# Kernel tuning notes

Measured on AMD Instinct MI355X. Metric: run time of the kernel, lower is better.

## Reference

```python
"""Hybrid streaming encoder layer (chunk-causal, CHUNK=64 frames), one inference step for two request groups sharing the same weights.

Layer (Conformer macaron + Griffin-style parallel gated merge):
  x = x + 0.5 * SwiGLU_1(RMSNorm(x))
  h = RMSNorm(x); u = h @ w_in  (single combined input projection; columns split among
      GLA q/k/v/output-gate/low-rank-forget-gate, SWA q/k/v and the two branch gates)
  A: GLA linear attention (4 heads, dk=128, dv=256, data-dependent low-rank diagonal forget gate),
     per-token causal recurrence evaluated chunkwise; per-head RMSNorm * swish output gate
  B: sliding-window GQA (16 q heads, 4 kv heads, head_dim 64) with QK-norm, T5 relative-position
     bias (32 buckets, one table shared by all layers) and learned per-head attention sinks;
     frame t reads its own chunk and the WINDOW//CHUNK = 2 previous chunks (banded blocks)
  x = x + (sigmoid(g_A) * (o_A @ Wb_A) + sigmoid(g_B) * (o_B @ Wb_B)) @ w_out
  x = x + 0.5 * SwiGLU_2(RMSNorm(x));  x = RMSNorm_final(x)

Inputs:
  x_prompt (BATCH, SEQ, D_MODEL)           first SEQ frames of BATCH new streams, positions 0..SEQ-1
  x_sample (DEC_BATCH, DEC_SEQ, D_MODEL)   next frames of DEC_BATCH running streams, positions PAST_LEN..
  cache_swa_k, cache_swa_v (DEPTH, DEC_BATCH, min(WINDOW, PAST_LEN), SWA_KV_HEADS, SWA_HD)
      newest window K (post QK-norm) / V rows, positions PAST_LEN-min(WINDOW,PAST_LEN)..PAST_LEN-1
  state_gla (DEPTH, DEC_BATCH, GLA_HEADS, GLA_DK, GLA_DV)   GLA recurrent state after PAST_LEN frames
  weights (per-layer ones have a leading DEPTH axis; rel_bias is shared by all layers)

Returns the tuple
  (y_prompt        (BATCH, SEQ, D_MODEL),
   y_sample        (DEC_BATCH, DEC_SEQ, D_MODEL),
   new_k_prompt    (DEPTH, BATCH, min(WINDOW, SEQ), SWA_KV_HEADS, SWA_HD),  last window K rows of the prompt
   new_v_prompt    (DEPTH, BATCH, min(WINDOW, SEQ), SWA_KV_HEADS, SWA_HD),
   new_gla_prompt  (DEPTH, BATCH, GLA_HEADS, GLA_DK, GLA_DV),              GLA state after SEQ frames
   new_k_sample    (DEPTH, DEC_BATCH, DEC_SEQ, SWA_KV_HEADS, SWA_HD),     K rows of the new frames
   new_v_sample    (DEPTH, DEC_BATCH, DEC_SEQ, SWA_KV_HEADS, SWA_HD),
   new_gla_sample  (DEPTH, DEC_BATCH, GLA_HEADS, GLA_DK, GLA_DV))         updated GLA state
"""
import math
import jax, jax.numpy as jnp
from jax import lax
import numpy as np

D_MODEL = 1024
BATCH = 4
SEQ = 4096
DEPTH = 1
DEC_BATCH = 16
DEC_SEQ = 16
PAST_LEN = 2048

CHUNK = 64
GLA_HEADS = 4
GLA_DK = 128
GLA_DV = 256
GLA_RANK = 16
GLA_TAU = 16.0
SWA_HEADS = 16
SWA_KV_HEADS = 4
SWA_HD = 64
SWA_GROUP = SWA_HEADS // SWA_KV_HEADS
WINDOW = 128
WIN_CHUNKS = WINDOW // CHUNK
SWA_KEYS = (WIN_CHUNKS + 1) * CHUNK
N_BUCKETS = 32
MAX_DISTANCE = 128
D_FF = 2816
EPS = 1e-6

GLA_QK = GLA_HEADS * GLA_DK
GLA_V = GLA_HEADS * GLA_DV
SWA_Q = SWA_HEADS * SWA_HD
SWA_KV = SWA_KV_HEADS * SWA_HD
IN_SPLITS = (GLA_QK, GLA_QK, GLA_V, GLA_V, GLA_RANK, SWA_Q, SWA_KV, SWA_KV, D_MODEL, D_MODEL)
IN_WIDTH = 2 * GLA_QK + 2 * GLA_V + GLA_RANK + SWA_Q + 2 * SWA_KV + 2 * D_MODEL


def rms_norm(x, g):
    xf = x.astype(jnp.float32)
    y = xf * lax.rsqrt(jnp.mean(xf * xf, axis=-1, keepdims=True) + EPS)
    return (y * g.astype(jnp.float32)).astype(x.dtype)


def swiglu_ffn(x, w_up, w_down):
    a, b = jnp.split(x @ w_up, 2, axis=-1)
    return (jax.nn.silu(a) * b) @ w_down


def t5_bucket(rel):
    nb = N_BUCKETS // 2
    ret = jnp.where(rel > 0, nb, 0)
    n = jnp.abs(rel)
    max_exact = nb // 2
    nf = jnp.maximum(n, 1).astype(jnp.float32)
    large = max_exact + (jnp.log(nf / max_exact) / math.log(MAX_DISTANCE / max_exact)
                         * (nb - max_exact)).astype(jnp.int32)
    large = jnp.minimum(large, nb - 1)
    return ret + jnp.where(n < max_exact, n, large)


def rel_pos_bias(rel_bias, qpos, kpos):
    bucket = t5_bucket(kpos[None, :] - qpos[:, None])
    b = jnp.transpose(rel_bias[bucket], (2, 0, 1)).astype(jnp.float32)
    return b.reshape(SWA_KV_HEADS, SWA_GROUP, qpos.shape[0], kpos.shape[0])


def window_mask(qpos, kpos):
    qc = (qpos // CHUNK)[..., :, None]
    kc = (kpos // CHUNK)[..., None, :]
    return (kpos[..., None, :] >= 0) & (kc <= qc) & (kc >= qc - WIN_CHUNKS)


def sink_attention(q, k, v, bias, sinks, mask):
    qg = q.reshape(q.shape[:-2] + (SWA_KV_HEADS, SWA_GROUP, SWA_HD))
    s = jnp.einsum('...qkgd,...skd->...kgqs', qg, k).astype(jnp.float32) * (SWA_HD ** -0.5) + bias
    s = jnp.where(mask, s, -jnp.inf)
    sink = sinks.astype(jnp.float32).reshape(SWA_KV_HEADS, SWA_GROUP, 1, 1)
    m = jnp.maximum(jnp.max(s, axis=-1, keepdims=True), sink)
    p = jnp.exp(s - m)
    probs = p / (jnp.sum(p, axis=-1, keepdims=True) + jnp.exp(sink - m))
    out = jnp.einsum('...kgqs,...skd->...qkgd', probs.astype(v.dtype), v)
    return out.reshape(out.shape[:-3] + (SWA_Q,))


def gla_chunk(S, q, k, v, g):
    L = q.shape[1]
    b = jnp.cumsum(g, axis=1)
    inter = jnp.einsum('blhk,bhkv->blhv', q * jnp.exp(b), S)
    causal = jnp.tril(jnp.ones((L, L), dtype=bool))[None, :, :, None, None]
    diff = b[:, :, None] - b[:, None, :]
    decay = jnp.exp(jnp.where(causal, diff, -jnp.inf))
    A = jnp.einsum('bthk,bshk,btshk->btsh', q, k, decay)
    intra = jnp.einsum('btsh,bshv->bthv', A, v)
    b_last = b[:, -1]
    k_dec = k * jnp.exp(b_last[:, None] - b)
    S_new = jnp.exp(b_last)[..., None] * S + jnp.einsum('bshk,bshv->bhkv', k_dec, v)
    return S_new, inter + intra


def mixer_project(h, w_in, gla_w_alpha, gla_b_alpha, q_norm, k_norm):
    lead = h.shape[:-1]
    offs = np.cumsum(IN_SPLITS)[:-1].tolist()
    gq, gk, gv, gr, ga, sq, sk, sv, gate_a, gate_b = jnp.split(h @ w_in, offs, axis=-1)
    f32 = jnp.float32
    q = gq.astype(f32).reshape(lead + (GLA_HEADS, GLA_DK)) * (GLA_DK ** -0.5)
    k = gk.astype(f32).reshape(lead + (GLA_HEADS, GLA_DK))
    v = gv.astype(f32).reshape(lead + (GLA_HEADS, GLA_DV))
    la = (jax.nn.log_sigmoid((ga @ gla_w_alpha + gla_b_alpha).astype(f32)) / GLA_TAU)
    la = la.reshape(lead + (GLA_HEADS, GLA_DK))
    sq = rms_norm(sq.reshape(lead + (SWA_HEADS, SWA_HD)), q_norm)
    sk = rms_norm(sk.reshape(lead + (SWA_KV_HEADS, SWA_HD)), k_norm)
    sv = sv.reshape(lead + (SWA_KV_HEADS, SWA_HD))
    return q, k, v, la, gr, sq, sk, sv, gate_a, gate_b


def mixer_merge(o_gla, gr, o_swa, gate_a, gate_b, gla_head_norm, w_branch, w_out):
    lead = o_swa.shape[:-1]
    o = rms_norm(o_gla, gla_head_norm).reshape(lead + (GLA_V,))
    o = (o * jax.nn.silu(gr.astype(jnp.float32))).astype(o_swa.dtype)
    y_a = o @ w_branch[:GLA_V]
    y_b = o_swa @ w_branch[GLA_V:]
    m = jax.nn.sigmoid(gate_a) * y_a + jax.nn.sigmoid(gate_b) * y_b
    return m @ w_out


def setup_inputs(seed: int = 0) -> dict:
    key = jax.random.key(seed)
    ks = jax.random.split(key, 24)
    f32 = jnp.float32

    def nrm(k, shape, scale):
        return jax.random.normal(k, shape, f32) * scale

    n_cache = min(WINDOW, PAST_LEN)
    return {
        "x_prompt": nrm(ks[0], (BATCH, SEQ, D_MODEL), 1.0),
        "x_sample": nrm(ks[1], (DEC_BATCH, DEC_SEQ, D_MODEL), 1.0),
        "cache_swa_k": nrm(ks[2], (DEPTH, DEC_BATCH, n_cache, SWA_KV_HEADS, SWA_HD), 1.0),
        "cache_swa_v": nrm(ks[3], (DEPTH, DEC_BATCH, n_cache, SWA_KV_HEADS, SWA_HD), 1.0),
        "state_gla": nrm(ks[4], (DEPTH, DEC_BATCH, GLA_HEADS, GLA_DK, GLA_DV), 0.5),
        "ffn1_norm": 1.0 + nrm(ks[5], (DEPTH, D_MODEL), 0.02),
        "ffn1_w_up": nrm(ks[6], (DEPTH, D_MODEL, 2 * D_FF), D_MODEL ** -0.5),
        "ffn1_w_down": nrm(ks[7], (DEPTH, D_FF, D_MODEL), D_FF ** -0.5),
        "mix_norm": 1.0 + nrm(ks[8], (DEPTH, D_MODEL), 0.02),
        "w_in": nrm(ks[9], (DEPTH, D_MODEL, IN_WIDTH), D_MODEL ** -0.5),
        "gla_w_alpha": nrm(ks[10], (DEPTH, GLA_RANK, GLA_QK), GLA_RANK ** -0.5),
        "gla_b_alpha": nrm(ks[11], (DEPTH, GLA_QK), 0.1),
        "gla_head_norm": 1.0 + nrm(ks[12], (DEPTH, GLA_DV), 0.02),
        "q_norm": 1.0 + nrm(ks[13], (DEPTH, SWA_HD), 0.02),
        "k_norm": 1.0 + nrm(ks[14], (DEPTH, SWA_HD), 0.02),
        "attn_sinks": nrm(ks[15], (DEPTH, SWA_HEADS), 0.5),
        "rel_bias": nrm(ks[16], (N_BUCKETS, SWA_HEADS), 0.1),
        "w_branch": nrm(ks[17], (DEPTH, GLA_V + SWA_Q, D_MODEL), GLA_V ** -0.5),
        "w_out": nrm(ks[18], (DEPTH, D_MODEL, D_MODEL), D_MODEL ** -0.5),
        "ffn2_norm": 1.0 + nrm(ks[19], (DEPTH, D_MODEL), 0.02),
        "ffn2_w_up": nrm(ks[20], (DEPTH, D_MODEL, 2 * D_FF), D_MODEL ** -0.5),
        "ffn2_w_down": nrm(ks[21], (DEPTH, D_FF, D_MODEL), D_FF ** -0.5),
        "final_norm": 1.0 + nrm(ks[22], (DEPTH, D_MODEL), 0.02),
    }


def reference(x_prompt, x_sample, cache_swa_k, cache_swa_v, state_gla,
              ffn1_norm, ffn1_w_up, ffn1_w_down, mix_norm, w_in, gla_w_alpha, gla_b_alpha,
              gla_head_norm, q_norm, k_norm, attn_sinks, rel_bias, w_branch, w_out,
              ffn2_norm, ffn2_w_up, ffn2_w_down, final_norm):
    B, S, _ = x_prompt.shape
    NC = S // CHUNK
    DB, L, _ = x_sample.shape
    n_cache = cache_swa_k.shape[2]

    q_loc = jnp.arange(CHUNK)
    k_loc = jnp.arange(SWA_KEYS) - WIN_CHUNKS * CHUNK
    blk = jnp.arange(NC)[:, None] * CHUNK
    mask_p = window_mask(blk + q_loc[None], blk + k_loc[None])[None, :, None, None]
    bias_p = rel_pos_bias(rel_bias, q_loc, k_loc)
    qpos_s = PAST_LEN + jnp.arange(L)
    kpos_s = jnp.concatenate([PAST_LEN - n_cache + jnp.arange(n_cache), qpos_s])
    mask_s = window_mask(qpos_s, kpos_s)
    bias_s = rel_pos_bias(rel_bias, qpos_s, kpos_s)

    def to_chunks(t):
        return jnp.moveaxis(t.reshape((B, NC, CHUNK) + t.shape[2:]), 1, 0)

    def gla_body(state, inp):
        return gla_chunk(state, *inp)

    xp, xs = x_prompt, x_sample
    kp_l, vp_l, sp_l, ks_l, vs_l, ss_l = [], [], [], [], [], []
    for l in range(DEPTH):
        xp = xp + 0.5 * swiglu_ffn(rms_norm(xp, ffn1_norm[l]), ffn1_w_up[l], ffn1_w_down[l])
        xs = xs + 0.5 * swiglu_ffn(rms_norm(xs, ffn1_norm[l]), ffn1_w_up[l], ffn1_w_down[l])

        q, k, v, la, gr, sq, sk, sv, ga, gb = mixer_project(
            rms_norm(xp, mix_norm[l]), w_in[l], gla_w_alpha[l], gla_b_alpha[l], q_norm[l], k_norm[l])
        S0 = jnp.zeros((B, GLA_HEADS, GLA_DK, GLA_DV), jnp.float32)
        S_fin, o_ch = lax.scan(gla_body, S0, (to_chunks(q), to_chunks(k), to_chunks(v), to_chunks(la)))
        o_gla = jnp.moveaxis(o_ch, 0, 1).reshape(B, S, GLA_HEADS, GLA_DV)
        qb = sq.reshape(B, NC, CHUNK, SWA_HEADS, SWA_HD)
        pad = jnp.zeros((B, WIN_CHUNKS, CHUNK, SWA_KV_HEADS, SWA_HD), sk.dtype)
        kpad = jnp.concatenate([pad, sk.reshape(B, NC, CHUNK, SWA_KV_HEADS, SWA_HD)], axis=1)
        vpad = jnp.concatenate([pad, sv.reshape(B, NC, CHUNK, SWA_KV_HEADS, SWA_HD)], axis=1)
        kb = jnp.concatenate([kpad[:, i:i + NC] for i in range(WIN_CHUNKS + 1)], axis=2)
        vb = jnp.concatenate([vpad[:, i:i + NC] for i in range(WIN_CHUNKS + 1)], axis=2)
        o_swa = sink_attention(qb, kb, vb, bias_p, attn_sinks[l], mask_p).reshape(B, S, SWA_Q)
        xp = xp + mixer_merge(o_gla, gr, o_swa, ga, gb, gla_head_norm[l], w_branch[l], w_out[l])
        n_keep = min(WINDOW, S)
        kp_l.append(sk[:, S - n_keep:])
        vp_l.append(sv[:, S - n_keep:])
        sp_l.append(S_fin.astype(state_gla.dtype))

        q, k, v, la, gr, sq, sk, sv, ga, gb = mixer_project(
            rms_norm(xs, mix_norm[l]), w_in[l], gla_w_alpha[l], gla_b_alpha[l], q_norm[l], k_norm[l])
        S_new, o_gla = gla_chunk(state_gla[l].astype(jnp.float32), q, k, v, la)
        k_all = jnp.concatenate([cache_swa_k[l].astype(sk.dtype), sk], axis=1)
        v_all = jnp.concatenate([cache_swa_v[l].astype(sv.dtype), sv], axis=1)
        o_swa = sink_attention(sq, k_all, v_all, bias_s, attn_sinks[l], mask_s)
        xs = xs + mixer_merge(o_gla, gr, o_swa, ga, gb, gla_head_norm[l], w_branch[l], w_out[l])
        ks_l.append(sk)
        vs_l.append(sv)
        ss_l.append(S_new.astype(state_gla.dtype))

        xp = xp + 0.5 * swiglu_ffn(rms_norm(xp, ffn2_norm[l]), ffn2_w_up[l], ffn2_w_down[l])
        xs = xs + 0.5 * swiglu_ffn(rms_norm(xs, ffn2_norm[l]), ffn2_w_up[l], ffn2_w_down[l])
        xp = rms_norm(xp, final_norm[l])
        xs = rms_norm(xs, final_norm[l])

    y_prompt = xp
    y_sample = xs
    new_k_prompt = jnp.stack(kp_l)
    new_v_prompt = jnp.stack(vp_l)
    new_gla_prompt = jnp.stack(sp_l)
    new_k_sample = jnp.stack(ks_l)
    new_v_sample = jnp.stack(vs_l)
    new_gla_sample = jnp.stack(ss_l)
    return (y_prompt, y_sample, new_k_prompt, new_v_prompt, new_gla_prompt, new_k_sample, new_v_sample, new_gla_sample)
```

## Files before the change

### kernel.hip

```cpp
#include <hip/hip_runtime.h>
#include <cstdio>
#include <cstdint>

#define LAS __attribute__((address_space(3)))
typedef unsigned short bf16_t;
typedef short bf16x8 __attribute__((ext_vector_type(8)));
typedef short s16x4 __attribute__((ext_vector_type(4)));
typedef float f32x4 __attribute__((ext_vector_type(4)));
typedef float f32x16 __attribute__((ext_vector_type(16)));
typedef unsigned u32x4 __attribute__((ext_vector_type(4)));
typedef unsigned u32x2 __attribute__((ext_vector_type(2)));
typedef float f32x2_t __attribute__((ext_vector_type(2)));
typedef __bf16 bf16x2_t __attribute__((ext_vector_type(2)));

constexpr int D = 1024, SEQ = 4096, NBATCH = 4, MP = NBATCH * SEQ, DBATCH = 16, DSEQ = 16, MS = DBATCH * DSEQ, M = MP + MS;
constexpr int FF = 2816, NUP = 2 * FF, NIN_V = 27 * 256;
constexpr int NCACHE = 128;
constexpr float EPS = 1e-6f;
constexpr float LOG2E = 1.4426950408889634f;

constexpr size_t MiB = 1u << 20;
constexpr size_t WS_CTL = 0, CTL_ZERO_BYTES = 64 * 1024;
constexpr size_t SSQ_BYTES = (size_t)M * 16 * 4;
constexpr size_t WS_SSQ = 65536, SSQ_STRIDE = SSQ_BYTES;
constexpr size_t WS_GA = WS_SSQ + 4 * SSQ_STRIDE;
constexpr size_t WS_DV = WS_GA + SSQ_BYTES;
constexpr size_t WS_XA = 5 * MiB + 512 * 1024;
constexpr size_t WS_QK = WS_XA + (size_t)M * 1024 * 2;
constexpr size_t WS_V = WS_QK + (size_t)M * 1024 * 2;
constexpr size_t WS_G = WS_V + (size_t)M * 1024 * 2;
constexpr size_t WS_AB = WS_G + (size_t)M * 2048 * 2;
constexpr size_t WS_SKV = WS_AB + (size_t)M * 2048 * 2;
constexpr size_t WS_WDN2 = WS_SKV + (size_t)M * 512 * 2;
constexpr size_t WS_END = WS_WDN2 + (size_t)1024 * FF * 2;
constexpr size_t WS_H = WS_V;
static_assert(WS_DV + 240 * 128 * 4 <= WS_XA && WS_XA + (size_t)M * 1024 * 2 <= WS_QK && WS_END <= 256 * MiB && (WS_GA % 16) == 0 && (WS_DV % 16) == 0 && (WS_WDN2 % 256) == 0, "ws map");
static_assert(WS_H + (size_t)M * FF * 2 <= WS_AB, "hidden overlay");
constexpr size_t OUT_Y = 0, OUT_KP = (size_t)M * D, OUT_VP = OUT_KP + 131072, OUT_GP = OUT_VP + 131072, OUT_KS = OUT_GP + 524288, OUT_VS = OUT_KS + 65536, OUT_GS = OUT_VS + 65536;
constexpr size_t OW_UP1 = 0, OW_DN1 = 11 * MiB, OW_IN = OW_DN1 + 5 * MiB + 512 * 1024, OW_BR = 30 * MiB, OW_OUT = 34 * MiB, OW_UP2 = 36 * MiB, OW_DN2 = 47 * MiB;
constexpr size_t O_DS = 0;
static_assert(OW_IN + (size_t)NIN_V * 1024 * 2 <= OW_BR && OW_DN2 + (size_t)1024 * FF * 2 <= (size_t)M * D * 4 && 240ull * 32768 * 4 <= OW_BR, "out map");

__device__ __forceinline__ unsigned cvtpk(float lo, float hi) { f32x2_t v = {lo, hi}; bf16x2_t b = __builtin_convertvector(v, bf16x2_t); return __builtin_bit_cast(unsigned, b); }
__device__ __forceinline__ float bf2f(unsigned short x) { return __uint_as_float((unsigned)x << 16); }
__device__ __forceinline__ float bflo(unsigned w) { return __uint_as_float(w << 16); }
__device__ __forceinline__ float bfhi(unsigned w) { return __uint_as_float(w & 0xffff0000u); }
__device__ __forceinline__ unsigned short f2bf(float f) { return (unsigned short)(cvtpk(f, 0.f) & 0xffffu); }
__device__ __forceinline__ float fast_exp(float x) { return __builtin_amdgcn_exp2f(x * LOG2E); }
__device__ __forceinline__ float sigmoidf_(float x) { return __builtin_amdgcn_rcpf(1.f + fast_exp(-x)); }
__device__ __forceinline__ float siluf_(float x) { return x * sigmoidf_(x); }
__device__ __forceinline__ int crow(int r, int hi) { return (r & 3) + 8 * (r >> 2) + 4 * hi; }
#if defined(__HIP_DEVICE_COMPILE__)
template <class T> __device__ __forceinline__ LAS T* opq(LAS T* p) { unsigned a = __builtin_bit_cast(unsigned, p); asm volatile("" : "+v"(a)); return __builtin_bit_cast(LAS T*, a); }
template <class T> __device__ __forceinline__ LAS T* opq_after(LAS T* p, float dep) { unsigned a = __builtin_bit_cast(unsigned, p); asm volatile("" : "+v"(a) : "v"(dep)); return __builtin_bit_cast(LAS T*, a); }
#else
template <class T> __device__ __forceinline__ LAS T* opq(LAS T* p) { return p; }
template <class T> __device__ __forceinline__ LAS T* opq_after(LAS T* p, float) { return p; }
#endif
#define LDS_WAIT() asm volatile("s_waitcnt lgkmcnt(0)" ::: "memory")
#define VM_WAIT() asm volatile("s_waitcnt vmcnt(0)" ::: "memory")
#define MFMA32(a, b, c) __builtin_amdgcn_mfma_f32_32x32x16_bf16((a), (b), (c), 0, 0, 0)

__device__ __forceinline__ float row_rstd(const float* ssq, int row) {
    const f32x4* p = (const f32x4*)(ssq + (size_t)row * 16);
    const f32x4 a = p[0], b = p[1], c = p[2], d = p[3];
    const float s = ((a[0] + a[1]) + (a[2] + a[3])) + ((b[0] + b[1]) + (b[2] + b[3])) + ((c[0] + c[1]) + (c[2] + c[3])) + ((d[0] + d[1]) + (d[2] + d[3]));
    return __builtin_amdgcn_rsqf(s * (1.0f / D) + EPS);
}


#define XC_SPIN_CAP (1u << 22)
__device__ __forceinline__ void xchg_rstd(float mine, LAS float* S, int nrows, float* slots, int myslot, int nslots, unsigned* cnt, unsigned need) {
    const int tid = threadIdx.x;
    if (tid < nrows) __hip_atomic_store((unsigned*)(slots + (size_t)tid * 16 + myslot), __float_as_uint(mine), __ATOMIC_RELAXED, __HIP_MEMORY_SCOPE_AGENT);
    asm volatile("s_waitcnt vmcnt(0)" ::: "memory");
    __syncthreads();
    if (tid < 64) {
        if (tid == 0) (void)__hip_atomic_fetch_add(cnt, 1u, __ATOMIC_RELAXED, __HIP_MEMORY_SCOPE_AGENT);
        unsigned sp = 0;
        while ((unsigned)__builtin_amdgcn_readfirstlane(__hip_atomic_load(cnt, __ATOMIC_RELAXED, __HIP_MEMORY_SCOPE_AGENT)) < need) { __builtin_amdgcn_s_sleep(2); if (++sp > XC_SPIN_CAP) break; }
        __builtin_amdgcn_fence(__ATOMIC_ACQUIRE, "agent");
        asm volatile("s_waitcnt vmcnt(0)" ::: "memory");
    }
    __syncthreads();
    if (tid < nrows) {
        float t = 0.f;
        for (int j = 0; j < nslots; ++j) t += __uint_as_float(__hip_atomic_load((unsigned*)(slots + (size_t)tid * 16 + j), __ATOMIC_RELAXED, __HIP_MEMORY_SCOPE_AGENT));
        S[tid] = __builtin_amdgcn_rsqf(t * (1.0f / D) + EPS);
    }
    __syncthreads();
}

namespace pg8 {
constexpr int BM = 256, BK = 64, HALF = 128, HTB = HALF * BK * 2, STAGE_BYTES = 8 * HTB, NXCD = 8, WGM = 4;
__host__ __device__ __forceinline__ int lds_byte(int r, int c) { const int st = (r >> 4) * 2 + (c >> 5), rr = r & 15, cc = c & 31, ob = rr * 64 + cc * 2; return st * 1024 + (ob ^ (((ob >> 9) & 1) << 5)); }
__host__ __device__ __forceinline__ void stage_rc(int b, int& R, int& C) { const int st = b / 1024, sb = b % 1024, swz = sb ^ (((sb >> 9) & 1) << 5); R = (st >> 1) * 16 + swz / 64; C = (st & 1) * 32 + (swz % 64) / 2; }
__host__ __device__ __forceinline__ int perm32(int rho) { const int n = rho >> 4, i = rho & 15; return 8 * (i >> 2) + 4 * n + (i & 3); }

struct Unit { int pm, pn, part, idx; };
struct Gemm { const bf16_t* A; const bf16_t* Bt; int lda, ldb, K; int koff; };

struct Sched {
    int nM, nN, nwg, G, c, psh;
    __device__ __forceinline__ void init(int M_, int N_, int G_, int c_, int psh_) { nM = M_ / BM; nN = N_ / BM; nwg = nM * nN; G = G_; c = c_; psh = psh_; }
    __device__ __forceinline__ bool next(int i, Unit& u) const {
        const long L = (long)(i >> psh) * G + c; if (L >= nwg) return false;
        int wgid = (int)L; { const int q = nwg / NXCD, r = nwg % NXCD, xcd = wgid % NXCD, off = wgid / NXCD; wgid = (xcd < r ? xcd * (q + 1) : r * (q + 1) + (xcd - r) * q) + off; }
        const int nig = WGM * nN, gid = wgid / nig, fm = gid * WGM, gsz = (nM - fm) < WGM ? (nM - fm) : WGM;
        u.pm = fm + ((wgid % nig) % gsz); u.pn = (wgid % nig) / gsz; u.part = i & ((1 << psh) - 1); u.idx = i; return true;
    }
};

typedef f32x4 Acc[2][2][4][2];

template <class Epi>
__device__ __forceinline__ void gemm_phase(LAS unsigned char* lds, const Gemm g, const Sched& S, const Epi& E) {
    const int tid = threadIdx.x, wid = __builtin_amdgcn_readfirstlane(tid >> 6), lane = tid & 63, wr = wid >> 2, wc = wid & 3, fr = lane & 15, fq = lane >> 4;
    const int K = g.K, nt = K / BK;
    unsigned voffA[2], voffB[2];
#pragma unroll
    for (int i = 0; i < 2; ++i) { int R, C; stage_rc(tid * 16 + i * 8192, R, C); const int Rb = (R & ~31) + perm32(R & 31);
        voffA[i] = (unsigned)(R * g.lda + C) * 2u; voffB[i] = (unsigned)(Rb * g.ldb + C) * 2u; }
    const size_t kstep = (size_t)(BK * 2);
    const size_t hstepA = (size_t)HALF * g.lda * 2, hstepB = (size_t)HALF * g.ldb * 2;
    const size_t tstepA = 2 * hstepA, tstepB = 2 * hstepB;
    const unsigned ldsw = (unsigned)wid * 1024u;
    const int aoff = lds_byte(wr * 64 + fr, fq * 8), boff = lds_byte(wc * 32 + fr, fq * 8);
#define PG8_SA(b, h) (((b) * 2 + (h)) * HTB)
#define PG8_SB(b, h) ((4 + (b) * 2 + (h)) * HTB)
#define PG8_STAGE(bufoff, gbase, voff) do { _Pragma("unroll") for (int _i = 0; _i < 2; ++_i) \
        __builtin_amdgcn_global_load_lds((const unsigned*)((const char*)(gbase) + (voff)[_i]), (LAS unsigned*)(lds + (bufoff) + ldsw + _i * 8192), 16, 0, 0); } while (0)
#define PG8_LDA(dst, b, h) do { _Pragma("unroll") for (int m = 0; m < 4; ++m) _Pragma("unroll") for (int k = 0; k < 2; ++k) dst[m][k] = *(const LAS bf16x8*)(lds + PG8_SA(b, h) + aoff + m * 2048 + k * 1024); } while (0)
#define PG8_LDB(dst, b, h) do { _Pragma("unroll") for (int n = 0; n < 2; ++n) _Pragma("unroll") for (int k = 0; k < 2; ++k) dst[n][k] = *(const LAS bf16x8*)(lds + PG8_SB(b, h) + boff + n * 2048 + k * 1024); } while (0)
#define PG8_MMA(ai, bj, At, Bt) do { __builtin_amdgcn_s_setprio(1); _Pragma("unroll") for (int m = 0; m < 4; ++m) _Pragma("unroll") for (int n = 0; n < 2; ++n) _Pragma("unroll") for (int k = 0; k < 2; ++k) \
        acc[ai][bj][m][n] = __builtin_amdgcn_mfma_f32_16x16x32_bf16(Bt[n][k], At[m][k], acc[ai][bj][m][n], 0, 0, 0); __builtin_amdgcn_s_setprio(0); } while (0)
#define PG8_WAIT_V(n) asm volatile("s_waitcnt vmcnt(" #n ")" ::: "memory")
#define PG8_WAIT_L(n) asm volatile("s_waitcnt lgkmcnt(" #n ")" ::: "memory")
#define PG8_BAR __builtin_amdgcn_s_barrier()
#define PG8_SCHED __builtin_amdgcn_sched_barrier(0)
    Unit cur, nxt; int ui = 0;
    if (!S.next(0, cur)) return;
    Acc acc;
#pragma unroll
    for (int a = 0; a < 2; ++a)
#pragma unroll
        for (int b = 0; b < 2; ++b)
#pragma unroll
            for (int m = 0; m < 4; ++m)
#pragma unroll
                for (int n = 0; n < 2; ++n) acc[a][b][m][n] = (f32x4){0.f, 0.f, 0.f, 0.f};
    bf16x8 At[4][2], B0[2][2], B1[2][2];
    const char* cA = (const char*)g.A + (size_t)cur.pm * tstepA + (size_t)cur.part * g.koff * 2; const char* cB = (const char*)g.Bt + (size_t)cur.pn * tstepB + (size_t)cur.part * g.koff * 2;
    PG8_STAGE(PG8_SB(0, 0), cB, voffB); PG8_STAGE(PG8_SB(0, 1), cB + hstepB, voffB); PG8_STAGE(PG8_SA(0, 0), cA, voffA); PG8_STAGE(PG8_SA(0, 1), cA + hstepA, voffA);
    if (wr == 1) PG8_BAR;
    PG8_WAIT_V(2); PG8_BAR;
    PG8_STAGE(PG8_SB(1, 0), cB + kstep, voffB); PG8_STAGE(PG8_SA(1, 0), cA + kstep, voffA); PG8_STAGE(PG8_SB(1, 1), cB + hstepB + kstep, voffB);
    PG8_WAIT_V(6); PG8_BAR;
    for (;;) {
        const bool has_next = S.next(ui + 1, nxt);
        const char* nA = has_next ? (const char*)g.A + (size_t)nxt.pm * tstepA + (size_t)nxt.part * g.koff * 2 : cA; const char* nB = has_next ? (const char*)g.Bt + (size_t)nxt.pn * tstepB + (size_t)nxt.part * g.koff * 2 : cB;
        for (int t = 0; t < nt; t += 2) {
            const bool last = (t == nt - 2);
            const char* a1 = cA + (size_t)(t + 1) * kstep;
            const char* a2 = last ? nA : cA + (size_t)(t + 2) * kstep; const char* b2 = last ? nB : cB + (size_t)(t + 2) * kstep;
            const char* a3 = a2 + kstep; const char* b3 = b2 + kstep;
            PG8_LDB(B0, 0, 0); PG8_LDB(B1, 0, 1); PG8_SCHED; PG8_LDA(At, 0, 0); PG8_STAGE(PG8_SA(1, 1), a1 + hstepA, voffA);
            PG8_WAIT_V(8); PG8_WAIT_L(0); PG8_BAR; PG8_MMA(0, 0, At, B0); PG8_MMA(0, 1, At, B1); PG8_BAR; PG8_SCHED;
            PG8_LDA(At, 0, 1); PG8_STAGE(PG8_SB(0, 0), b2, voffB); PG8_STAGE(PG8_SB(0, 1), b2 + hstepB, voffB); PG8_STAGE(PG8_SA(0, 0), a2, voffA);
            PG8_WAIT_V(8); PG8_WAIT_L(0); PG8_BAR; PG8_MMA(1, 0, At, B0); PG8_MMA(1, 1, At, B1); PG8_BAR; PG8_SCHED;
            PG8_LDB(B0, 1, 0); PG8_LDB(B1, 1, 1); PG8_SCHED; PG8_LDA(At, 1, 0); PG8_STAGE(PG8_SA(0, 1), a2 + hstepA, voffA);
            PG8_WAIT_V(8); PG8_WAIT_L(0); PG8_BAR; PG8_MMA(0, 0, At, B0); PG8_MMA(0, 1, At, B1); PG8_BAR; PG8_SCHED;
            PG8_LDA(At, 1, 1); PG8_STAGE(PG8_SB(1, 0), b3, voffB); PG8_STAGE(PG8_SB(1, 1), b3 + hstepB, voffB); PG8_STAGE(PG8_SA(1, 0), a3, voffA);
            PG8_WAIT_V(8); PG8_WAIT_L(0); PG8_BAR; PG8_MMA(1, 0, At, B0); PG8_MMA(1, 1, At, B1); PG8_BAR; PG8_SCHED;
        }
        if (wr == 0) PG8_BAR;
        if constexpr (!Epi::AFTER_DRAIN) E(acc, cur, wr, wc, fr, fq);
        if (!has_next) break;
        if (!(Epi::KEEP_PART0 && cur.part == 0))
#pragma unroll
        for (int a = 0; a < 2; ++a)
#pragma unroll
            for (int b = 0; b < 2; ++b)
#pragma unroll
                for (int m = 0; m < 4; ++m)
#pragma unroll
                    for (int n = 0; n < 2; ++n) acc[a][b][m][n] = (f32x4){0.f, 0.f, 0.f, 0.f};
        cur = nxt; cA = nA; cB = nB; ++ui;
        if (wr == 1) PG8_BAR;
    }
    PG8_WAIT_V(0);
    PG8_BAR;
    if constexpr (Epi::AFTER_DRAIN) E.fused(acc, cur, wr, wc, fr, fq, lds);
#undef PG8_SA
#undef PG8_SB
#undef PG8_STAGE
#undef PG8_LDA
#undef PG8_LDB
#undef PG8_MMA
#undef PG8_WAIT_V
#undef PG8_WAIT_L
#undef PG8_BAR
#undef PG8_SCHED
}

__device__ __forceinline__ u32x4 pack8(const f32x4 a, const f32x4 b) { u32x4 w; w.x = cvtpk(a[0], a[1]); w.y = cvtpk(a[2], a[3]); w.z = cvtpk(b[0], b[1]); w.w = cvtpk(b[2], b[3]); return w; }
__device__ __forceinline__ void unpack8(const u32x4 w, f32x4& a, f32x4& b) { a = (f32x4){bflo(w.x), bfhi(w.x), bflo(w.y), bfhi(w.y)}; b = (f32x4){bflo(w.z), bfhi(w.z), bflo(w.w), bfhi(w.w)}; }

struct EpiSwiglu {
    static constexpr bool AFTER_DRAIN = false, KEEP_PART0 = false;
    bf16_t* H; const LAS float* rtab;
    __device__ __forceinline__ void operator()(const Acc& acc, const Unit& u, int wr, int wc, int fr, int fq) const {
        const int col0 = u.pn * 128 + wc * 32 + 8 * fq;
        const LAS float* rt = rtab + u.idx * 256 + wr * 64 + fr;
#pragma unroll
        for (int ai = 0; ai < 2; ++ai)
#pragma unroll
            for (int m = 0; m < 4; ++m) {
                const int row = u.pm * BM + ai * HALF + wr * 64 + m * 16 + fr; const float r = rt[ai * HALF + m * 16];
                f32x4 h0, h1;
#pragma unroll
                for (int e = 0; e < 4; ++e) { h0[e] = siluf_(acc[ai][0][m][0][e] * r) * (acc[ai][1][m][0][e] * r); h1[e] = siluf_(acc[ai][0][m][1][e] * r) * (acc[ai][1][m][1][e] * r); }
                *(u32x4*)(H + (size_t)row * FF + col0) = pack8(h0, h1);
            }
    }
};
template <bool BASE_BF16, bool OUT_F32, bool OUT_BF16> struct EpiResidual {
    static constexpr bool AFTER_DRAIN = false, KEEP_PART0 = false;
    static_assert(BASE_BF16, "the residual stream is bf16");
    const void* base; const void* base_s; float* outf; bf16_t* outb; float* ssq; float scale;
    __device__ __forceinline__ void operator()(const Acc& acc, const Unit& u, int wr, int wc, int fr, int fq) const {
        const size_t off0 = (size_t)(u.pm * BM + wr * 64 + fr) * D + u.pn * BM + wc * 32 + 8 * fq;
        u32x4 bw[2][4][2];
#pragma unroll
        for (int ai = 0; ai < 2; ++ai)
#pragma unroll
            for (int m = 0; m < 4; ++m)
#pragma unroll
                for (int bj = 0; bj < 2; ++bj) bw[ai][m][bj] = *(const u32x4*)((const bf16_t*)base + off0 + (size_t)(ai * HALF + m * 16) * D + bj * HALF);
#pragma unroll
        for (int ai = 0; ai < 2; ++ai)
#pragma unroll
            for (int m = 0; m < 4; ++m) {
                const int row = u.pm * BM + ai * HALF + wr * 64 + m * 16 + fr; float s = 0.f;
#pragma unroll
                for (int bj = 0; bj < 2; ++bj) {
                    const size_t off = off0 + (size_t)(ai * HALF + m * 16) * D + bj * HALF;
                    f32x4 b0, b1; unpack8(bw[ai][m][bj], b0, b1);
                    const f32x4 v0 = b0 + acc[ai][bj][m][0] * scale, v1 = b1 + acc[ai][bj][m][1] * scale;
                    s += (v0[0] * v0[0] + v0[1] * v0[1]) + (v0[2] * v0[2] + v0[3] * v0[3]) + (v1[0] * v1[0] + v1[1] * v1[1]) + (v1[2] * v1[2] + v1[3] * v1[3]);
                    if (OUT_F32) { *(f32x4*)(outf + off) = v0; *(f32x4*)(outf + off + 4) = v1; }
                    if (OUT_BF16) *(u32x4*)(outb + off) = pack8(v0, v1);
                }
                s += __shfl_xor(s, 16); s += __shfl_xor(s, 32);
                if (fq == 0) ssq[(size_t)row * 16 + u.pn * 4 + wc] = s;
            }
    }
};
struct EpiIn {
    static constexpr bool AFTER_DRAIN = false, KEEP_PART0 = false;
    bf16_t *QK, *V, *G, *AB, *SKV; float* GA; const LAS float* rtab; const float *qn, *kn; float* out;
#define EPI_IN_ROWS(...) _Pragma("unroll") for (int ai = 0; ai < 2; ++ai) _Pragma("unroll") for (int m = 0; m < 4; ++m) { \
            const int row = u.pm * BM + ai * HALF + wr * 64 + m * 16 + fr; const float r = rt[ai * HALF + m * 16]; f32x4 v[2][2]; \
            _Pragma("unroll") for (int bj = 0; bj < 2; ++bj) _Pragma("unroll") for (int n = 0; n < 2; ++n) v[bj][n] = acc[ai][bj][m][n] * r; \
            __VA_ARGS__ }
    __device__ __forceinline__ void operator()(const Acc& acc, const Unit& u, int wr, int wc, int fr, int fq) const {
        const int pn = u.pn, cpos = wc * 32 + 8 * fq;
        const LAS float* rt = rtab + u.idx * 256 + wr * 64 + fr;
        if (pn >= 18 && pn < 26) {
            EPI_IN_ROWS({
                bf16_t* dst = G + (size_t)row * 2048 + (pn - 18) * 128 + cpos;
                f32x4 r0, r1, s0, s1;
                _Pragma("unroll") for (int e = 0; e < 4; ++e) {
                    const float ea0 = fast_exp(-v[0][0][e]), ea1 = fast_exp(-v[0][1][e]), eb0 = fast_exp(-v[1][0][e]), eb1 = fast_exp(-v[1][1][e]);
                    s0[e] = __builtin_amdgcn_rcpf(1.f + eb0); s1[e] = __builtin_amdgcn_rcpf(1.f + eb1);
                    r0[e] = (1.f + eb0) * __builtin_amdgcn_rcpf(1.f + ea0); r1[e] = (1.f + eb1) * __builtin_amdgcn_rcpf(1.f + ea1);
                }
                *(u32x4*)dst = pack8(r0, r1); *(u32x4*)(dst + 1024) = pack8(s0, s1);
            })
        } else if (pn < 12 || pn == 17) {
            bf16_t* dst0; size_t ld; float sc = 1.f;
            if (pn < 4) { dst0 = QK + pn * 256; ld = 1024; if (pn < 2) sc = 0.08838834764831845f; }
            else if (pn < 8) { dst0 = V + (pn - 4) * 256; ld = 1024; }
            else if (pn < 12) { dst0 = AB + (pn - 8) * 256; ld = 2048; }
            else { dst0 = SKV + 256; ld = 512; }
            EPI_IN_ROWS({
                bf16_t* dst = dst0 + (size_t)row * ld;
                _Pragma("unroll") for (int bj = 0; bj < 2; ++bj) *(u32x4*)(dst + bj * HALF + cpos) = pack8(v[bj][0] * sc, v[bj][1] * sc);
                if (pn == 17) {
                    float* o = nullptr;
                    if (u.pm == 64) o = out + OUT_VS + (size_t)(row - MP) * 256;
                    else if ((u.pm & 15) == 15 && ai == 1) o = out + OUT_VP + (size_t)((row >> 12) * 128 + ((row & 4095) - 3968)) * 256;
                    if (o) {
                        _Pragma("unroll") for (int bj = 0; bj < 2; ++bj) { *(f32x4*)(o + bj * HALF + cpos) = v[bj][0]; *(f32x4*)(o + bj * HALF + cpos + 4) = v[bj][1]; }
                    }
                }
            })
        } else if (pn < 17) {
            f32x4 gq[2][2];
            { const float* gn = pn < 16 ? qn : kn;
              _Pragma("unroll") for (int bj = 0; bj < 2; ++bj) { gq[bj][0] = *(const f32x4*)(gn + bj * 32 + 8 * fq); gq[bj][1] = *(const f32x4*)(gn + bj * 32 + 8 * fq + 4); } }
            const bool isq = pn < 16;
            EPI_IN_ROWS({
                float s = 0.f;
                _Pragma("unroll") for (int bj = 0; bj < 2; ++bj)
                    _Pragma("unroll") for (int n = 0; n < 2; ++n) s += (v[bj][n][0] * v[bj][n][0] + v[bj][n][1] * v[bj][n][1]) + (v[bj][n][2] * v[bj][n][2] + v[bj][n][3] * v[bj][n][3]);
                s += __shfl_xor(s, 16); s += __shfl_xor(s, 32);
                const float hr = __builtin_amdgcn_rsqf(s * (1.0f / 64.0f) + EPS);
                const float sc = isq ? (0.125f * LOG2E) * hr : hr;
                bf16_t* dst = isq ? AB + (size_t)row * 2048 + 1024 + ((pn - 12) * 4 + wc) * 64 : SKV + (size_t)row * 512 + wc * 64;
                float* o = nullptr;
                if (!isq) { if (u.pm == 64) o = out + OUT_KS + (size_t)(row - MP) * 256 + wc * 64;
                            else if ((u.pm & 15) == 15 && ai == 1) o = out + OUT_KP + (size_t)((row >> 12) * 128 + ((row & 4095) - 3968)) * 256 + wc * 64; }
                _Pragma("unroll") for (int bj = 0; bj < 2; ++bj) {
                    const int ch = bj * 32 + 8 * fq;
                    const f32x4 w0 = v[bj][0] * sc * gq[bj][0], w1 = v[bj][1] * sc * gq[bj][1];
                    *(u32x4*)(dst + ch) = pack8(w0, w1);
                    if (o) { *(f32x4*)(o + ch) = w0; *(f32x4*)(o + ch + 4) = w1; }
                }
            })
        } else {
            EPI_IN_ROWS({
                if (wc == 0 && fq < 2) { *(f32x4*)(GA + (size_t)row * 16 + 8 * fq) = v[0][0]; *(f32x4*)(GA + (size_t)row * 16 + 8 * fq + 4) = v[0][1]; }
            })
        }
    }
#undef EPI_IN_ROWS
};
struct EpiMerge {
    static constexpr bool AFTER_DRAIN = false, KEEP_PART0 = true;
    bf16_t* G; bf16_t* Go; int omask;
    __device__ __forceinline__ void operator()(Acc& acc, const Unit& u, int wr, int wc, int fr, int fq) const {
        const size_t off0 = (size_t)(u.pm * BM + wr * 64 + fr) * 2048 + u.pn * BM + wc * 32 + 8 * fq + (u.part ? 1024 : 0);
        u32x4 gw[2][4][2];
#pragma unroll
        for (int ai = 0; ai < 2; ++ai)
#pragma unroll
            for (int m = 0; m < 4; ++m)
#pragma unroll
                for (int bj = 0; bj < 2; ++bj) gw[ai][m][bj] = *(const u32x4*)(G + off0 + (size_t)(ai * HALF + m * 16) * 2048 + bj * HALF);
#pragma unroll
        for (int ai = 0; ai < 2; ++ai)
#pragma unroll
            for (int m = 0; m < 4; ++m) {
                const int row = u.pm * BM + ai * HALF + wr * 64 + m * 16 + fr;
#pragma unroll
                for (int bj = 0; bj < 2; ++bj) {
                    f32x4 a0, a1; unpack8(gw[ai][m][bj], a0, a1);
                    if (u.part == 0) { acc[ai][bj][m][0] *= a0; acc[ai][bj][m][1] *= a1; }
                    else {
                        bf16_t* po = Go + (size_t)(row & omask) * 2048 + u.pn * BM + bj * HALF + wc * 32 + 8 * fq;
                        *(u32x4*)po = pack8(a0 * acc[ai][bj][m][0], a1 * acc[ai][bj][m][1]);
                    }
                }
            }
    }
};
struct EpiFinal {
    static constexpr bool AFTER_DRAIN = true, KEEP_PART0 = false;
    const bf16_t* base; float* out; const float* gain; float* slots; unsigned* cnt; float scale;
    __device__ __forceinline__ void fused(Acc& acc, const Unit& u, int wr, int wc, int fr, int fq, LAS unsigned char* lds) const {
        LAS float* Pw = (LAS float*)lds; LAS float* S = (LAS float*)(lds + 4096);
#pragma unroll
        for (int ai = 0; ai < 2; ++ai)
#pragma unroll
            for (int m = 0; m < 4; ++m) {
                const int rt = ai * HALF + wr * 64 + m * 16 + fr; const int row = u.pm * BM + rt; float s = 0.f;
#pragma unroll
                for (int bj = 0; bj < 2; ++bj) {
                    const size_t off = (size_t)row * D + u.pn * BM + bj * HALF + wc * 32 + 8 * fq;
                    f32x4 b0, b1; unpack8(*(const u32x4*)(base + off), b0, b1);
                    const f32x4 v0 = b0 + acc[ai][bj][m][0] * scale, v1 = b1 + acc[ai][bj][m][1] * scale;
                    acc[ai][bj][m][0] = v0; acc[ai][bj][m][1] = v1;
                    s += (v0[0] * v0[0] + v0[1] * v0[1]) + (v0[2] * v0[2] + v0[3] * v0[3]) + (v1[0] * v1[0] + v1[1] * v1[1]) + (v1[2] * v1[2] + v1[3] * v1[3]);
                }
                s += __shfl_xor(s, 16); s += __shfl_xor(s, 32);
                if (fq == 0) Pw[rt * 4 + wc] = s;
            }
        __syncthreads();
        float mine = 0.f;
        if (threadIdx.x < 256) { const f32x4 p = *(const LAS f32x4*)(Pw + threadIdx.x * 4); mine = (p[0] + p[1]) + (p[2] + p[3]); }
        xchg_rstd(mine, S, 256, slots + (size_t)u.pm * BM * 16, u.pn, 4, cnt + 64 * u.pm, 4u);
        f32x4 gg[2][2];
#pragma unroll
        for (int bj = 0; bj < 2; ++bj) { const int col = u.pn * BM + bj * HALF + wc * 32 + 8 * fq; gg[bj][0] = *(const f32x4*)(gain + col); gg[bj][1] = *(const f32x4*)(gain + col + 4); }
#pragma unroll
        for (int ai = 0; ai < 2; ++ai)
#pragma unroll
            for (int m = 0; m < 4; ++m) {
                const int rt = ai * HALF + wr * 64 + m * 16 + fr; const int row = u.pm * BM + rt; const float rs = S[rt];
#pragma unroll
                for (int bj = 0; bj < 2; ++bj) {
                    const int col = u.pn * BM + bj * HALF + wc * 32 + 8 * fq; const size_t off = (size_t)row * D + col;
                    *(f32x4*)(out + off) = acc[ai][bj][m][0] * rs * gg[bj][0]; *(f32x4*)(out + off + 4) = acc[ai][bj][m][1] * rs * gg[bj][1];
                }
            }
    }
};
}

#define XB_TMO      128
#define XB_XCNT(j)  (256  + 64 * (j))
#define XB_XSUB(j)  (1280 + 64 * (j))
#define XB_XGEN(j)  (2304 + 64 * (j))
#define XB_TOP      3328
#define XB_TOPGEN   3392
#define XCD_BAR_WORDS 3456
#define XB_SPIN_CAP (1u << 20)
__device__ __forceinline__ unsigned xb_ld(unsigned* p)              { return __hip_atomic_load(p, __ATOMIC_RELAXED, __HIP_MEMORY_SCOPE_AGENT); }
__device__ __forceinline__ unsigned xb_add(unsigned* p, unsigned v) { return __hip_atomic_fetch_add(p, v, __ATOMIC_RELAXED, __HIP_MEMORY_SCOPE_AGENT); }
__device__ __forceinline__ unsigned xb_xcc_id() { return (unsigned)__builtin_amdgcn_s_getreg((3 << 11) | 20) & 0xFu; }
#define XB_SPIN(cond, bar) do { unsigned _sp = 0; while (cond) { __builtin_amdgcn_s_sleep(1); \
    if ((++_sp & 255u) == 0u) { if (xb_ld(&(bar)[XB_TMO])) break; if (_sp > XB_SPIN_CAP) { atomicAdd(&(bar)[XB_TMO], 1u); break; } } } } while (0)
struct XcdBarrier { unsigned* bar; unsigned x; volatile LAS unsigned* st; };
__device__ __forceinline__ XcdBarrier xcd_barrier_post(unsigned* bar, volatile LAS unsigned* st) {
    XcdBarrier b; b.bar = bar; b.x = xb_xcc_id(); b.st = st;
    if (threadIdx.x == 0) (void)xb_add(&bar[XB_XCNT(b.x)], 1u);
    return b;
}
__device__ __forceinline__ void xcd_barrier_complete(unsigned* bar, unsigned x, unsigned& nloc, unsigned& nx) {
    const unsigned G = gridDim.x * gridDim.y * gridDim.z;
    unsigned sum, cnt, mine, sp = 0u;
    for (;;) {
        sum = 0u; cnt = 0u; mine = 0u;
#pragma unroll
        for (unsigned j = 0; j < 16; ++j) { const unsigned c = xb_ld(&bar[XB_XCNT(j)]); sum += c; cnt += (c > 0u) ? 1u : 0u; mine = (j == x) ? c : mine; }
        if (sum == G) break;
        __builtin_amdgcn_s_sleep(1);
        if ((++sp & 255u) == 0u) { if (xb_ld(&bar[XB_TMO])) break; if (sp > XB_SPIN_CAP) { atomicAdd(&bar[XB_TMO], 1u); break; } }
    }
    nloc = mine > 0u ? mine : 1u; nx = cnt > 0u ? cnt : 1u;
}
__device__ __forceinline__ void xcd_barrier(const XcdBarrier& b) {
    asm volatile("s_waitcnt vmcnt(0)" ::: "memory");
    __syncthreads();
    if (threadIdx.x == 0) {
        unsigned* bar = b.bar;
        __builtin_amdgcn_s_waitcnt(0);
        unsigned nloc = b.st[0], nx = b.st[1];
        if (nloc == 0u) { xcd_barrier_complete(bar, b.x, nloc, nx); b.st[0] = nloc; b.st[1] = nx; }
        const unsigned old = xb_add(&bar[XB_XSUB(b.x)], 1u);
        const unsigned gen = old / nloc;
        if (old + 1u == (gen + 1u) * nloc) {
            __builtin_amdgcn_fence(__ATOMIC_RELEASE, "agent");
            asm volatile("s_waitcnt vmcnt(0)" ::: "memory");
            const unsigned og = xb_add(&bar[XB_TOP], 1u);
            const unsigned tg = og / nx;
            if (og + 1u == (tg + 1u) * nx) xb_add(&bar[XB_TOPGEN], 1u);
            else XB_SPIN(xb_ld(&bar[XB_TOPGEN]) == tg, bar);
            __builtin_amdgcn_fence(__ATOMIC_ACQUIRE, "agent");
            xb_add(&bar[XB_XGEN(b.x)], 1u);
            asm volatile("s_waitcnt vmcnt(0)" ::: "memory");
        } else {
            XB_SPIN(xb_ld(&bar[XB_XGEN(b.x)]) == gen, bar);
            __builtin_amdgcn_fence(__ATOMIC_ACQUIRE, "agent");
            asm volatile("s_waitcnt vmcnt(0)" ::: "memory");
        }
    }
    __syncthreads();
}

constexpr int NWAVES = 8, NTHREADS = 512;
constexpr int RING_BYTES = 131072;
constexpr int MISC_OFF = RING_BYTES + 320;
constexpr int LDS_BYTES = 147456;

struct Params {
    const float* in[23]; float* out; unsigned char* ws; int ph_lo, ph_hi;
};

__device__ __forceinline__ float wave_sum(float v) {
#pragma unroll
    for (int o = 1; o < 64; o <<= 1) v += __shfl_xor(v, o);
    return v;
}

__device__ __forceinline__ int vgroup_src(int kind, int g, int& cnt) {
    cnt = 32;
    if (kind == 0) return g * 32;
    if (kind == 1) { const int pn = g >> 3, tg = g & 7; return (tg >> 2) * FF + pn * 128 + (tg & 3) * 32; }
    const int tile = g >> 3, tg = g & 7;
    if (tile < 12) return g * 32;
    if (tile < 17) { const int bj = tg >> 2, wc = tg & 3; const int base = tile < 16 ? 3088 + (tile - 12) * 256 : 4112; return base + 64 * wc + 32 * bj; }
    if (tile == 17) return 4368 + tg * 32;
    if (tile < 26) return 4624 + (tg >> 2) * 1024 + (tile - 18) * 128 + (tg & 3) * 32;
    if (tg == 0) { cnt = 16; return 3072; }
    cnt = 0; return 0;
}
struct ConvSet { f32x4 v[8]; f32x4 g0, g1; };
struct ConvJob { const float* W; const float* gain; bf16_t* WT; int K, Norig, kind, kb, g; };
constexpr int G_UP = NUP / 32, G_DN = D / 32, G_IN = NIN_V / 32, G_BR = D / 32;
constexpr int I_UP = (D / 64) * G_UP, I_DN = (FF / 64) * G_DN, I_IN = (D / 64) * G_IN, I_BR = (2048 / 64) * G_BR, I_OUT = (D / 64) * G_BR;
template <int LIST> __host__ __device__ constexpr int conv_count() { return LIST == 0 ? I_UP : LIST == 1 ? I_DN + I_IN + I_BR + I_OUT : LIST == 2 ? I_UP : I_DN; }
template <int LIST> __device__ __forceinline__ ConvJob conv_job(int r, const Params& P) {
    unsigned char* outb = (unsigned char*)P.out; ConvJob j;
#define CJ_SET(W_, K_, N_, kind_, gain_, WT_, NG_) do { j.W = (W_); j.K = (K_); j.Norig = (N_); j.kind = (kind_); j.gain = (gain_); j.WT = (bf16_t*)(WT_); j.kb = r / (NG_); j.g = r % (NG_); } while (0)
    if (LIST == 0) CJ_SET(P.in[6], D, NUP, 1, P.in[5], outb + OW_UP1, G_UP);
    else if (LIST == 2) CJ_SET(P.in[20], D, NUP, 1, P.in[19], outb + OW_UP2, G_UP);
    else if (LIST == 3) CJ_SET(P.in[21], FF, D, 0, nullptr, P.ws + WS_WDN2, G_DN);
    else if (r < I_DN) CJ_SET(P.in[7], FF, D, 0, nullptr, outb + OW_DN1, G_DN);
    else if ((r -= I_DN) < I_IN) CJ_SET(P.in[9], D, 6672, 2, P.in[8], outb + OW_IN, G_IN);
    else if ((r -= I_IN) < I_BR) CJ_SET(P.in[17], 2048, D, 0, nullptr, outb + OW_BR, G_BR);
    else { r -= I_BR; CJ_SET(P.in[18], D, D, 0, nullptr, outb + OW_OUT, G_BR); }
#undef CJ_SET
    return j;
}
__device__ __forceinline__ void conv_fetch(const ConvJob& j, int lane, ConvSet& s) {
    const int k0 = 64 * j.kb; int cnt; const int src = vgroup_src(j.kind, j.g, cnt);
    const int ks = lane >> 3, n4 = (lane & 7) * 4, c = lane & 7; const bool okc = n4 < cnt;
    const float* gp = j.gain ? j.gain + k0 + 8 * c : j.W;
    s.g0 = *(const f32x4*)gp; s.g1 = *(const f32x4*)(gp + 4);
    const float* wp = j.W + (size_t)(k0 + ks) * j.Norig + src + (okc ? n4 : 0);
#pragma unroll
    for (int i = 0; i < 8; ++i) s.v[i] = *(const f32x4*)(wp + (size_t)(8 * i) * j.Norig);
}
__device__ __forceinline__ void conv_emit(const ConvJob& j, int lane, const ConvSet& s, LAS float* scr) {
    const int k0 = 64 * j.kb; int cnt; (void)vgroup_src(j.kind, j.g, cnt);
    const int ks = lane >> 3, n4 = (lane & 7) * 4, c = lane & 7; const bool okc = n4 < cnt;
    const f32x4 one = (f32x4){1.f, 1.f, 1.f, 1.f}; const f32x4 g0 = j.gain ? s.g0 : one, g1 = j.gain ? s.g1 : one;
#pragma unroll
    for (int i = 0; i < 8; ++i) { LAS float* sp = scr + (8 * i + ks) * 33 + n4;
#pragma unroll
        for (int e = 0; e < 4; ++e) sp[e] = okc ? s.v[i][e] : 0.f; }
    LDS_WAIT(); asm volatile("" ::: "memory");
#pragma unroll
    for (int q = 0; q < 4; ++q) { const int nn = (lane >> 3) + 8 * q; const LAS float* sr = scr + (8 * c) * 33 + nn;
        u32x4 o; o.x = cvtpk(sr[0 * 33] * g0[0], sr[1 * 33] * g0[1]); o.y = cvtpk(sr[2 * 33] * g0[2], sr[3 * 33] * g0[3]); o.z = cvtpk(sr[4 * 33] * g1[0], sr[5 * 33] * g1[1]); o.w = cvtpk(sr[6 * 33] * g1[2], sr[7 * 33] * g1[3]);
        *(u32x4*)(j.WT + (size_t)(j.g * 32 + nn) * j.K + k0 + 8 * c) = o; }
    LDS_WAIT(); asm volatile("" ::: "memory");
}
#define CONV_LANDED(s_) do { asm volatile("" :: "v"((s_).v[0]), "v"((s_).v[1]), "v"((s_).v[2]), "v"((s_).v[3]), "v"((s_).v[4]), "v"((s_).v[5]), "v"((s_).v[6]), "v"((s_).v[7]), "v"((s_).g0), "v"((s_).g1)); } while (0)
template <int LIST> __device__ __forceinline__ void convert_list(int first, int stride, const Params& P, LAS float* scr, int lane) {
    constexpr int n = conv_count<LIST>();
    if (first >= n) return;
    ConvSet A, B, C;
#define CONV_JOB(it_) conv_job<LIST>((it_) < n ? (it_) : n - 1, P)
    conv_fetch(CONV_JOB(first), lane, A); conv_fetch(CONV_JOB(first + stride), lane, B);
    CONV_LANDED(A); CONV_LANDED(B);
    for (int it = first; it < n; it += 3 * stride) {
        conv_fetch(CONV_JOB(it + 2 * stride), lane, C); conv_emit(CONV_JOB(it), lane, A, scr);
        conv_fetch(CONV_JOB(it + 3 * stride), lane, A); if (it + stride < n) conv_emit(CONV_JOB(it + stride), lane, B, scr);
        conv_fetch(CONV_JOB(it + 4 * stride), lane, B); if (it + 2 * stride < n) conv_emit(CONV_JOB(it + 2 * stride), lane, C, scr);
    }
#undef CONV_JOB
}

namespace swa {
constexpr int KST = 72, VSS = 96;
constexpr int OFF_K = 0, OFF_V = 192 * KST * 2, OFF_TBL = OFF_V + 192 * VSS * 2, LDS_USED = OFF_TBL + 4 * 256 * 4;
typedef short v4i16_t __attribute__((ext_vector_type(4)));
__device__ __forceinline__ s16x4 tr16(const LAS bf16_t* p) { return __builtin_bit_cast(s16x4, __builtin_amdgcn_ds_read_tr16_b64_v4i16((LAS v4i16_t*)p)); }
__device__ __forceinline__ int t5_bucket(int rel) {
    const int n = rel < 0 ? -rel : rel; const int ret = rel > 0 ? 16 : 0;
    if (n < 8) return ret + n;
    int large = 8 + (int)(2.0f * __log2f((float)n * 0.125f) + 1e-4f); if (large > 15) large = 15;
    return ret + large;
}
struct Item { int b, kh, c, kvmin, kvmax; bool samp; };
__device__ __forceinline__ Item decode(int item) {
    Item t; t.samp = item >= 1024;
    if (!t.samp) { t.b = item >> 8; t.kh = (item >> 6) & 3; t.c = item & 63; } else { const int s = item - 1024; t.b = s >> 2; t.kh = s & 3; t.c = 0; }
    t.kvmin = t.samp ? 0 : (t.c >= 2 ? 0 : 128 - 64 * t.c); t.kvmax = t.samp ? 144 : 192; return t;
}
__device__ __forceinline__ void fetch(const Item& t, const bf16_t* SKV, const float* cache_k, const float* cache_v, u32x4 (&kw)[3], u32x4 (&vw)[3]) {
    const int tid = threadIdx.x, ch = tid & 7;
#pragma unroll
    for (int i = 0; i < 3; ++i) {
        const int kv = (tid >> 3) + 64 * i;
        kw[i] = (u32x4){0u, 0u, 0u, 0u}; vw[i] = kw[i];
        if (t.samp && i < 2) {
            const float* pk = cache_k + ((size_t)(t.b * 128 + kv) * 4 + t.kh) * 64 + ch * 8; const float* pv = cache_v + ((size_t)(t.b * 128 + kv) * 4 + t.kh) * 64 + ch * 8;
            const f32x4 k0 = *(const f32x4*)pk, k1 = *(const f32x4*)(pk + 4), v0 = *(const f32x4*)pv, v1 = *(const f32x4*)(pv + 4);
            kw[i] = pg8::pack8(k0, k1); vw[i] = pg8::pack8(v0, v1);
        } else {
            const int kvc = kv < t.kvmin ? t.kvmin : (kv >= t.kvmax ? t.kvmax - 1 : kv);
            const size_t row = t.samp ? (size_t)(MP + t.b * 16 + (kvc - 128)) : (size_t)(t.b * SEQ + 64 * (t.c - 2) + kvc);
            const bf16_t* p = SKV + row * 512 + t.kh * 64 + ch * 8;
            kw[i] = *(const u32x4*)p; vw[i] = *(const u32x4*)(p + 256);
        }
    }
}
__device__ __forceinline__ void phase(LAS unsigned char* lds, int bx, int G, bf16_t* AB, bf16_t* dummy, const bf16_t* SKV, const float* cache_k, const float* cache_v, const float* sinks, const float* rel_bias) {
    const int tid = threadIdx.x, lane = tid & 63, r = lane & 31, h = lane >> 5; const int w = __builtin_amdgcn_readfirstlane(tid >> 6);
    LAS bf16_t* Ks = (LAS bf16_t*)(lds + OFF_K); LAS bf16_t* Vs = (LAS bf16_t*)(lds + OFF_V); LAS float* tbl = (LAS float*)(lds + OFF_TBL);
    constexpr int NITEMS = 1024 + 64;
    const bool bal = (G == 256);
    int cnt;
    if (!bal) cnt = bx < NITEMS ? (NITEMS - bx + G - 1) / G : 0;
    else if (bx < 208) cnt = ((bx & 63) < 16 || (bx >= 160 && bx < 192)) ? 5 : 4;
    else cnt = bx < 240 ? 3 : 4;
    if (cnt == 0) return;
    auto item_of = [&](int k) -> int {
        if (!bal) return bx + k * G;
        if (bx >= 240) return k * 256 + 208 + (bx - 240);
        if (bx >= 208) return k * 256 + 224 + (bx - 208);
        if (k < 4) return k * 256 + bx;
        return (bx & 63) < 16 ? 1024 + 4 * (bx & 63) + (bx >> 6) : 3 * 256 + 224 + (bx - 160);
    };
    int cur_kh = -1;
    u32x4 kw[3], vw[3]; bf16x8 qn[4];
#define SWA_QFETCH(tt) do { size_t qrow_; int g_; if (!(tt).samp) { g_ = w >> 1; qrow_ = (size_t)((tt).b * SEQ + 64 * (tt).c + 32 * (w & 1) + r); } \
        else { const int ir_ = (32 * w + r) & 63; g_ = ir_ >> 4; qrow_ = (size_t)(MP + (tt).b * 16 + (ir_ & 15)); } \
        const bf16_t* Qp_ = AB + qrow_ * 2048 + 1024 + (4 * (tt).kh + g_) * 64; \
        _Pragma("unroll") for (int s_ = 0; s_ < 4; ++s_) qn[s_] = *(const bf16x8*)(Qp_ + 16 * s_ + 8 * h); } while (0)
    { const Item t0 = decode(item_of(0)); fetch(t0, SKV, cache_k, cache_v, kw, vw); SWA_QFETCH(t0); }
    asm volatile("" :: "v"(kw[0]), "v"(kw[1]), "v"(kw[2]), "v"(vw[0]), "v"(vw[1]), "v"(vw[2]));
    asm volatile("" :: "v"(qn[0]), "v"(qn[1]), "v"(qn[2]), "v"(qn[3]));
    for (int k = 0; k < cnt; ++k) {
        const Item t = decode(item_of(k));
        const bool samp = t.samp; const int b = t.b, kh = t.kh, c = t.c, kvmin = t.kvmin, kvmax = t.kvmax;
        {
            LAS bf16_t* kwp = opq(Ks + (tid >> 3) * KST + (tid & 7) * 8); LAS bf16_t* vwp = opq(Vs + (tid >> 3) * VSS + (tid & 7) * 8);
#pragma unroll
            for (int i = 0; i < 3; ++i) { const int kv = (tid >> 3) + 64 * i; const bool ok = kv >= kvmin && kv < kvmax; const u32x4 z4 = (u32x4){0u, 0u, 0u, 0u};
                *(LAS u32x4*)(kwp + 64 * i * KST) = ok ? kw[i] : z4; *(LAS u32x4*)(vwp + 64 * i * VSS) = ok ? vw[i] : z4; }
            if (kh != cur_kh) {
                LAS float* twp = opq(tbl + tid);
#pragma unroll
                for (int i = 0; i < 2; ++i) { const int idx = tid + 512 * i, g = idx >> 8, ii = idx & 255; twp[512 * i] = ii == 255 ? LOG2E * sinks[4 * kh + g] : LOG2E * rel_bias[t5_bucket(ii - 191) * 16 + 4 * kh + g]; }
                cur_kh = kh;
            }
        }
        __syncthreads();
        const bool active = !samp || w < 2;
        int g = 0, tq = 0;
        if (!samp) { g = w >> 1; tq = 32 * (w & 1) + r; }
        else { const int ir = (32 * w + r) & 63; g = ir >> 4; tq = ir & 15; }
        bf16x8 qf[4];
#pragma unroll
        for (int s = 0; s < 4; ++s) qf[s] = qn[s];
        if (k + 1 < cnt) { const Item tn = decode(item_of(k + 1)); fetch(tn, SKV, cache_k, cache_v, kw, vw); SWA_QFETCH(tn); }
        if (active) {
            f32x16 sc[6];
            {
                const LAS bf16_t* krp = opq(Ks + r * KST + 8 * h);
#pragma unroll
                for (int blk = 0; blk < 6; ++blk) {
                    f32x16 a = {0.f, 0.f, 0.f, 0.f, 0.f, 0.f, 0.f, 0.f, 0.f, 0.f, 0.f, 0.f, 0.f, 0.f, 0.f, 0.f};
#pragma unroll
                    for (int s = 0; s < 4; ++s) { const bf16x8 kf = *(const LAS bf16x8*)(krp + (32 * blk) * KST + 16 * s); a = MFMA32(kf, qf[s], a); }
                    sc[blk] = a;
                }
            }
            const float sink = tbl[g * 256 + 255];
            const LAS float* tb = opq(tbl + g * 256 + 63 - tq + 4 * h);
            const unsigned vm = (kvmax >= 192 ? 0xffffffu : ((1u << (kvmax >> 3)) - 1u)) & ~((1u << (kvmin >> 3)) - 1u);
            float mx = sink;
#pragma unroll
            for (int blk = 0; blk < 6; ++blk) {
#pragma unroll
                for (int i = 0; i < 16; ++i) { const float v = sc[blk][i] + tb[32 * blk + (i & 3) + 8 * (i >> 2)]; sc[blk][i] = v; mx = fmaxf(mx, v); }
                __builtin_amdgcn_sched_barrier(0);
            }
            mx = fmaxf(mx, __shfl_xor(mx, 32));
            float l = 0.f;
#pragma unroll
            for (int blk = 0; blk < 6; ++blk)
#pragma unroll
                for (int q4 = 0; q4 < 4; ++q4) {
                    const float vf = (float)((vm >> (4 * blk + q4)) & 1u);
                    float ps = 0.f;
#pragma unroll
                    for (int e = 0; e < 4; ++e) { const float p = __builtin_amdgcn_exp2f(sc[blk][4 * q4 + e] - mx) * vf; sc[blk][4 * q4 + e] = p; ps += p; }
                    l += ps;
                }
            l += __shfl_xor(l, 32);
            l += __builtin_amdgcn_exp2f(sink - mx);
            const float inv = 1.0f / l;
            f32x16 o[2];
#pragma unroll
            for (int d = 0; d < 2; ++d) o[d] = (f32x16){0.f, 0.f, 0.f, 0.f, 0.f, 0.f, 0.f, 0.f, 0.f, 0.f, 0.f, 0.f, 0.f, 0.f, 0.f, 0.f};
            const LAS bf16_t* vrp = opq_after(Vs + (4 * h + ((lane & 15) >> 2)) * VSS + 16 * ((lane >> 4) & 1) + 4 * (lane & 3), inv);
#pragma unroll
            for (int blk = 0; blk < 6; ++blk) {
#pragma unroll
                for (int s2 = 0; s2 < 2; ++s2) {
                    u32x4 pw; pw.x = cvtpk(sc[blk][8 * s2 + 0] * inv, sc[blk][8 * s2 + 1] * inv); pw.y = cvtpk(sc[blk][8 * s2 + 2] * inv, sc[blk][8 * s2 + 3] * inv);
                    pw.z = cvtpk(sc[blk][8 * s2 + 4] * inv, sc[blk][8 * s2 + 5] * inv); pw.w = cvtpk(sc[blk][8 * s2 + 6] * inv, sc[blk][8 * s2 + 7] * inv);
                    const bf16x8 pa = __builtin_bit_cast(bf16x8, pw);
#pragma unroll
                    for (int d = 0; d < 2; ++d) {
                        const LAS bf16_t* vp = vrp + (32 * blk + 16 * s2) * VSS + 32 * d;
                        const s16x4 lo = tr16(vp), hi = tr16(vp + 8 * VSS);
                        const bf16x8 vb = __builtin_shufflevector(lo, hi, 0, 1, 2, 3, 4, 5, 6, 7);
                        o[d] = MFMA32(pa, vb, o[d]);
                    }
                }
                __builtin_amdgcn_sched_barrier(0);
            }
            {
                const size_t orow0 = samp ? (size_t)(MP + b * 16) : (size_t)(b * SEQ + 64 * c + 32 * (w & 1));
                const int og0 = samp ? 2 * w : (w >> 1);
                bf16_t* ub = (dummy ? dummy + (orow0 & 2047) * 2048 : AB + orow0 * 2048) + 1024 + (4 * kh + og0) * 64;
                const unsigned lo = (unsigned)(4 * h * 2048 + r);
#pragma unroll
                for (int i = 0; i < 16; ++i) {
                    const int ro = samp ? ((i & 3) + 8 * ((i >> 2) & 1)) * 2048 + (i >> 3) * 64 : ((i & 3) + 8 * (i >> 2)) * 2048;
                    (ub + ro)[lo] = f2bf(o[0][i]); (ub + ro + 32)[lo] = f2bf(o[1][i]);
                }
            }
        }
        __syncthreads();
    }
#undef SWA_QFETCH
}
}

namespace gla {
constexpr int QST = 136, TST = 72, VST = 288;
constexpr int OFF_QS = 0, OFF_KS = OFF_QS + 64 * QST * 2, OFF_KDT = OFF_KS + 64 * QST * 2, OFF_A = OFF_KDT + 128 * TST * 2, OFF_VS = OFF_A + 64 * TST * 2;
constexpr int OFF_GA = OFF_VS + 64 * VST * 2, OFF_EB = OFF_GA + 16 * 68 * 4, OFF_CS = OFF_EB + 512, OFF_PART = OFF_CS + 2048, LDS_USED = OFF_PART + 2048;
static_assert(LDS_USED <= RING_BYTES && (OFF_VS % 16) == 0, "gla lds");
typedef short v4i16_t __attribute__((ext_vector_type(4)));
__device__ __forceinline__ s16x4 tr16(const LAS bf16_t* p) { return __builtin_bit_cast(s16x4, __builtin_amdgcn_ds_read_tr16_b64_v4i16((LAS v4i16_t*)p)); }
__device__ __forceinline__ float log_sigmoid(float z) { const float az = fabsf(z); return fminf(z, 0.f) - 0.6931471805599453f * __builtin_amdgcn_logf(1.f + __builtin_amdgcn_exp2f(-az * LOG2E)); }

template <bool FULL, bool PARTIAL  >
__device__ __forceinline__ void span(LAS unsigned char* lds, int row0, int nch, int nvalid_, int hd, const bf16_t* QK, const bf16_t* V, bf16_t* AB, const float* GA,
                                     const float* w_alpha, const float* b_alpha, const float* head_norm, const float* S0, float* Sout, float* Dout, bf16_t* dummy = nullptr) {
    const int tid = threadIdx.x, lane = tid & 63, r = lane & 31, h = lane >> 5; const int w = __builtin_amdgcn_readfirstlane(tid >> 6);
    const int kk = tid & 127, tg = tid >> 7;
    const int nvalid = PARTIAL ? nvalid_ : 64;
    LAS bf16_t* QS = (LAS bf16_t*)(lds + OFF_QS); LAS bf16_t* KS = (LAS bf16_t*)(lds + OFF_KS); LAS bf16_t* KdT = (LAS bf16_t*)(lds + OFF_KDT); LAS bf16_t* Ab = (LAS bf16_t*)(lds + OFF_A);
    LAS bf16_t* VS = (LAS bf16_t*)(lds + OFF_VS); LAS float* GAs = (LAS float*)(lds + OFF_GA); LAS float* EB = (LAS float*)(lds + OFF_EB); LAS float* CS = (LAS float*)(lds + OFF_CS);
    LAS float* PART = (LAS float*)(lds + OFF_PART);
    float wal[16];
#pragma unroll
    for (int i = 0; i < 16; ++i) wal[i] = w_alpha[i * 512 + hd * 128 + kk];
    const float bal = b_alpha[hd * 128 + kk];
    f32x16 Sacc[4];
    if (FULL && S0) {
        const float* s0p = S0 + (size_t)(4 * h) * 256 + 32 * w + r;
#pragma unroll
        for (int kb = 0; kb < 4; ++kb)
#pragma unroll
            for (int i = 0; i < 16; ++i) Sacc[kb][i] = s0p[(32 * kb + (i & 3) + 8 * (i >> 2)) * 256];
    } else {
#pragma unroll
        for (int kb = 0; kb < 4; ++kb)
#pragma unroll
            for (int i = 0; i < 16; ++i) Sacc[kb][i] = 0.f;
    }
    float dsum = 0.f;
    f32x4 raw_ga; u32x4 raw_k[2], raw_q[2];
    const int nv1 = nvalid - 1;
    const u32x4 z4 = (u32x4){0u, 0u, 0u, 0u};
#define GLA_FETCH_KG(cc) do { const int crow_ = row0 + 64 * (cc); int t_ = tid; asm volatile("" : "+v"(t_)); \
        const float* gau_ = GA + (size_t)crow_ * 16; const bf16_t* qku_ = QK + (size_t)crow_ * 1024 + hd * 128; \
        raw_ga = *(const f32x4*)(gau_ + (unsigned)(min(t_ >> 2, nv1) * 16 + (t_ & 3) * 4)); if (PARTIAL) { if ((t_ >> 2) >= nvalid) raw_ga = (f32x4){0.f, 0.f, 0.f, 0.f}; } \
        _Pragma("unroll") for (int i_ = 0; i_ < 2; ++i_) { raw_k[i_] = *(const u32x4*)(qku_ + 512 + (unsigned)(min((t_ >> 4) + 32 * i_, nv1) * 1024 + (t_ & 15) * 8)); if (PARTIAL) raw_k[i_] = ((t_ >> 4) + 32 * i_ < nvalid) ? raw_k[i_] : z4; \
            if (FULL) { raw_q[i_] = *(const u32x4*)(qku_ + (unsigned)(min((t_ >> 4) + 32 * i_, nv1) * 1024 + (t_ & 15) * 8)); if (PARTIAL) raw_q[i_] = ((t_ >> 4) + 32 * i_ < nvalid) ? raw_q[i_] : z4; } } } while (0)
#define GLA_FETCH_QV(cc) do { const int crow_ = row0 + 64 * (cc); int t_ = tid; asm volatile("" : "+v"(t_)); \
        const bf16_t* vu_ = V + (size_t)crow_ * 1024 + hd * 256; const bf16_t* qku_ = QK + (size_t)crow_ * 1024 + hd * 128; \
        _Pragma("unroll") for (int i_ = 0; i_ < 4; ++i_) { raw_v[i_] = *(const u32x4*)(vu_ + (unsigned)(min((t_ >> 5) + 16 * i_, nv1) * 1024 + (t_ & 31) * 8)); if (PARTIAL) raw_v[i_] = ((t_ >> 5) + 16 * i_ < nvalid) ? raw_v[i_] : z4; } } while (0)
    GLA_FETCH_KG(0);
    asm volatile("" :: "v"(raw_ga), "v"(raw_k[0]), "v"(raw_k[1]));
    if (FULL) asm volatile("" :: "v"(raw_q[0]), "v"(raw_q[1]));
    for (int c = 0; c < nch; ++c) {
        const int crow0 = row0 + 64 * c;
        if (tid < 256) { LAS float* gp_ = GAs + ((tid & 3) * 4) * 68 + (tid >> 2); gp_[0] = raw_ga[0]; gp_[68] = raw_ga[1]; gp_[136] = raw_ga[2]; gp_[204] = raw_ga[3]; }
        {
            LAS bf16_t* ks_st = opq(KS + (tid >> 4) * QST + (tid & 15) * 8);
#pragma unroll
            for (int i = 0; i < 2; ++i) { *(LAS u32x4*)(ks_st + 32 * i * QST) = raw_k[i]; if (FULL) *(LAS u32x4*)(ks_st - 64 * QST + 32 * i * QST) = raw_q[i]; }
        }
        u32x4 raw_v[4];
        GLA_FETCH_QV(c);
        __syncthreads();
        float bc[16]; float run = 0.f;
        const LAS float* ga_r = opq(GAs + 16 * tg);
        LAS float* cs_p = opq(CS + kk);
#pragma unroll
        for (int j = 0; j < 16; ++j) bc[j] = bal;
#pragma unroll
        for (int r2 = 0; r2 < 16; ++r2)
#pragma unroll
            for (int q4 = 0; q4 < 4; ++q4) { const f32x4 gq = *(const LAS f32x4*)(ga_r + r2 * 68 + q4 * 4);
#pragma unroll
                for (int e = 0; e < 4; ++e) bc[4 * q4 + e] += gq[e] * wal[r2]; }
#pragma unroll
        for (int j = 0; j < 16; ++j) { float la = log_sigmoid(bc[j]) * 0.0625f; if (PARTIAL) la = (16 * tg + j < nvalid) ? la : 0.f; run += la; bc[j] = run; }
        cs_p[tg * 128] = run;
        __syncthreads();
        float offs = 0.f, blast = 0.f;
#pragma unroll
        for (int g2 = 0; g2 < 4; ++g2) { const float cs = cs_p[g2 * 128]; blast += cs; if (g2 < tg) offs += cs; }
        const float eblast = fast_exp(blast);
        if (tg == 0) { EB[kk] = eblast; dsum += blast; }
        {
            LAS bf16_t* qs_e = opq(QS + (16 * tg) * QST + kk); LAS bf16_t* ks_e = qs_e + 64 * QST;
            LAS bf16_t* kdt_w = opq(KdT + kk * TST + 16 * tg);
            unsigned kdw[8];
#pragma unroll
            for (int j = 0; j < 16; j += 2) {
                const float b0 = bc[j] + offs, b1 = bc[j + 1] + offs;
                const float k0 = bf2f(ks_e[j * QST]), k1 = bf2f(ks_e[(j + 1) * QST]);
                const float e0 = fast_exp(b0), e1 = fast_exp(b1), r0 = __builtin_amdgcn_rcpf(e0), r1 = __builtin_amdgcn_rcpf(e1);
                const float kt0 = k0 * r0, kt1 = k1 * r1;
                kdw[j >> 1] = cvtpk(kt0 * eblast, kt1 * eblast);
                if (FULL) {
                    const float q0 = bf2f(qs_e[j * QST]), q1 = bf2f(qs_e[(j + 1) * QST]);
                    qs_e[j * QST] = f2bf(q0 * e0); qs_e[(j + 1) * QST] = f2bf(q1 * e1);
                    ks_e[j * QST] = f2bf(kt0); ks_e[(j + 1) * QST] = f2bf(kt1);
                }
            }
            *(LAS u32x4*)(kdt_w) = (u32x4){kdw[0], kdw[1], kdw[2], kdw[3]};
            *(LAS u32x4*)(kdt_w + 8) = (u32x4){kdw[4], kdw[5], kdw[6], kdw[7]};
        }
        {
            LAS bf16_t* vs_st = opq(VS + (tid >> 5) * VST + (tid & 31) * 8);
#pragma unroll
            for (int i = 0; i < 4; ++i) *(LAS u32x4*)(vs_st + 16 * i * VST) = raw_v[i];
        }
        if (c + 1 < nch) GLA_FETCH_KG(c + 1);
        __syncthreads();
        f32x16 oT[2]; u32x2 grv[2][4]; f32x4 hn[4];
        bf16x8 vfr[4];
        if (FULL) {
            if (w < 3) {
                const int tb = w == 0 ? 0 : 1, sb = w == 2 ? 1 : 0;
                const LAS bf16_t* qa_r = opq(QS + (32 * tb + r) * QST + 8 * h); const LAS bf16_t* kb_r = opq(KS + (32 * sb + r) * QST + 8 * h);
                f32x16 a = {0.f, 0.f, 0.f, 0.f, 0.f, 0.f, 0.f, 0.f, 0.f, 0.f, 0.f, 0.f, 0.f, 0.f, 0.f, 0.f};
#pragma unroll
                for (int s = 0; s < 8; ++s) {
                    const bf16x8 qa = *(const LAS bf16x8*)(qa_r + 16 * s);
                    const bf16x8 kb2 = *(const LAS bf16x8*)(kb_r + 16 * s);
                    a = MFMA32(qa, kb2, a);
                }
                LAS bf16_t* ab_w = opq(Ab + (32 * tb + 4 * h) * TST + 32 * sb + r);
                const int dl = 32 * sb + r - 32 * tb - 4 * h;
#pragma unroll
                for (int i = 0; i < 16; ++i) ab_w[((i & 3) + 8 * (i >> 2)) * TST] = f2bf(dl <= (i & 3) + 8 * (i >> 2) ? a[i] : 0.f);
            }
            const LAS bf16_t* qt_r4 = opq(QS + r * QST + 4 * h);
#pragma unroll
            for (int tb = 0; tb < 2; ++tb) oT[tb] = (f32x16){0.f, 0.f, 0.f, 0.f, 0.f, 0.f, 0.f, 0.f, 0.f, 0.f, 0.f, 0.f, 0.f, 0.f, 0.f, 0.f};
#pragma unroll
            for (int kb = 0; kb < 4; ++kb) {
#pragma unroll
                for (int s2 = 0; s2 < 2; ++s2) {
                    u32x4 sw; sw.x = cvtpk(Sacc[kb][8 * s2 + 0], Sacc[kb][8 * s2 + 1]); sw.y = cvtpk(Sacc[kb][8 * s2 + 2], Sacc[kb][8 * s2 + 3]);
                    sw.z = cvtpk(Sacc[kb][8 * s2 + 4], Sacc[kb][8 * s2 + 5]); sw.w = cvtpk(Sacc[kb][8 * s2 + 6], Sacc[kb][8 * s2 + 7]);
                    const bf16x8 sb = __builtin_bit_cast(bf16x8, sw);
#pragma unroll
                    for (int tb = 0; tb < 2; ++tb) {
                        const LAS bf16_t* qp = qt_r4 + (32 * tb) * QST + 32 * kb + 16 * s2;
                        const s16x4 lo = *(const LAS s16x4*)qp, hi = *(const LAS s16x4*)(qp + 8);
                        const bf16x8 qa = __builtin_shufflevector(lo, hi, 0, 1, 2, 3, 4, 5, 6, 7);
                        oT[tb] = MFMA32(sb, qa, oT[tb]);
                    }
                }
                __builtin_amdgcn_sched_barrier(0);
            }
            __syncthreads();
            {
                const LAS bf16_t* vt_r = opq(VS + (8 * h + ((lane & 15) >> 2)) * VST + 32 * w + 16 * ((lane >> 4) & 1) + 4 * (lane & 3));
#pragma unroll
                for (int s4 = 0; s4 < 4; ++s4) { const s16x4 vlo = tr16(vt_r + (16 * s4) * VST), vhi = tr16(vt_r + (16 * s4 + 4) * VST); vfr[s4] = __builtin_shufflevector(vlo, vhi, 0, 1, 2, 3, 4, 5, 6, 7); }
            }
#pragma unroll
            for (int tb = 0; tb < 2; ++tb)
#pragma unroll
                for (int q4 = 0; q4 < 4; ++q4) grv[tb][q4] = *(const u32x2*)(AB + (size_t)crow0 * 2048 + hd * 256 + 32 * w + 8 * q4 + (unsigned)(min(32 * tb + r, nv1) * 2048 + 4 * h));
#pragma unroll
            for (int q4 = 0; q4 < 4; ++q4) hn[q4] = *(const f32x4*)(head_norm + 32 * w + 4 * h + 8 * q4);
            const LAS bf16_t* ab_r = opq(Ab + r * TST + 8 * h);
#pragma unroll
            for (int tb = 0; tb < 2; ++tb)
#pragma unroll
                for (int sb = 0; sb < 2; ++sb) {
                    if (sb > tb) continue;
#pragma unroll
                    for (int s2 = 0; s2 < 2; ++s2) {
                        const bf16x8 aa = *(const LAS bf16x8*)(ab_r + (32 * tb) * TST + 32 * sb + 16 * s2);
                        oT[tb] = MFMA32(vfr[2 * sb + s2], aa, oT[tb]);
                    }
                }
        }
        const LAS bf16_t* kdt_r = opq(KdT + r * TST + 8 * h);
        if (!FULL) {
            const LAS bf16_t* vt_r2 = opq(VS + (8 * h + ((lane & 15) >> 2)) * VST + 32 * w + 16 * ((lane >> 4) & 1) + 4 * (lane & 3));
#pragma unroll
            for (int s4 = 0; s4 < 4; ++s4) { const s16x4 vlo = tr16(vt_r2 + (16 * s4) * VST), vhi = tr16(vt_r2 + (16 * s4 + 4) * VST); vfr[s4] = __builtin_shufflevector(vlo, vhi, 0, 1, 2, 3, 4, 5, 6, 7); }
        }
        const LAS float* eb_r = opq(EB + 4 * h);
#pragma unroll
        for (int kb = 0; kb < 4; ++kb) {
#pragma unroll
            for (int q4 = 0; q4 < 4; ++q4) { const f32x4 e = *(const LAS f32x4*)(eb_r + 32 * kb + 8 * q4);
#pragma unroll
                for (int e2 = 0; e2 < 4; ++e2) Sacc[kb][4 * q4 + e2] *= e[e2]; }
#pragma unroll
            for (int s = 0; s < 4; ++s) {
                const bf16x8 ka = *(const LAS bf16x8*)(kdt_r + (32 * kb) * TST + 16 * s);
                Sacc[kb] = MFMA32(ka, vfr[s], Sacc[kb]);
            }
            __builtin_amdgcn_sched_barrier(0);
        }
        LAS float* part_p = opq(PART + r);
        if (FULL) {
#pragma unroll
            for (int tb = 0; tb < 2; ++tb) { float p = 0.f;
#pragma unroll
                for (int i = 0; i < 16; ++i) p += oT[tb][i] * oT[tb][i];
                p += __shfl_xor(p, 32);
                if (h == 0) part_p[w * 64 + 32 * tb] = p; }
        }
        __syncthreads();
        if (FULL) {
#pragma unroll
            for (int tb = 0; tb < 2; ++tb) {
                float tot = 0.f;
#pragma unroll
                for (int w2 = 0; w2 < 8; ++w2) tot += part_p[w2 * 64 + 32 * tb];
                const float rs = __builtin_amdgcn_rsqf(tot * (1.0f / 256.0f) + EPS);
                if (32 * tb + r < nvalid) {
                    bf16_t* gp = (dummy ? dummy + (size_t)((crow0 + 32 * tb) & 2047) * 2048 : AB + (size_t)(crow0 + 32 * tb) * 2048) + hd * 256 + 32 * w + (unsigned)(r * 2048 + 4 * h);
#pragma unroll
                    for (int q4 = 0; q4 < 4; ++q4) {
                        const f32x4 g4 = (f32x4){bflo(grv[tb][q4].x), bfhi(grv[tb][q4].x), bflo(grv[tb][q4].y), bfhi(grv[tb][q4].y)};
                        f32x4 y;
#pragma unroll
                        for (int e = 0; e < 4; ++e) y[e] = oT[tb][4 * q4 + e] * rs * hn[q4][e] * siluf_(g4[e]);
                        *(u32x2*)(gp + 8 * q4) = (u32x2){cvtpk(y[0], y[1]), cvtpk(y[2], y[3])};
                    }
                }
            }
        }
    }
#undef GLA_FETCH_KG
#undef GLA_FETCH_QV
    if (Sout) {
#pragma unroll
        for (int kb = 0; kb < 4; ++kb)
#pragma unroll
            for (int i = 0; i < 16; ++i) Sout[(size_t)(32 * kb + crow(i, h)) * 256 + 32 * w + r] = Sacc[kb][i];
    }
    if (!FULL && tg == 0) Dout[kk] = fast_exp(dsum);
    __syncthreads();
}
}


namespace skinny {
typedef float f32x4v __attribute__((ext_vector_type(4)));
template <int NPARTS, int STEPS  , bool FINAL, class Epi>
__device__ __forceinline__ void phase(LAS unsigned char* lds, const bf16_t* A, int lda, const bf16_t* Bt, int ldb, int koff, float* ssq, int G, int bx, const Epi& E,
                                      const float* gain = nullptr, float* out = nullptr, unsigned* cnt = nullptr) {
    const int tid = threadIdx.x, lane = tid & 63, fr = lane & 15, fq = lane >> 4; const int w = __builtin_amdgcn_readfirstlane(tid >> 6);
    LAS f32x4* red = (LAS f32x4*)lds;
    LAS float* sred = (LAS float*)(lds + 8 * NPARTS * 4 * 64 * 16);
    constexpr int UB = STEPS > 4 ? 4 : STEPS;
    for (int pi = bx; pi < 256; pi += G) {
        const int rg = pi >> 4, cg = pi & 15;
        f32x4 acc[NPARTS][4];
#pragma unroll
        for (int p = 0; p < NPARTS; ++p) {
#pragma unroll
            for (int nt = 0; nt < 4; ++nt) acc[p][nt] = (f32x4){0.f, 0.f, 0.f, 0.f};
            const bf16_t* wp = Bt + (size_t)(64 * cg + fr) * ldb + p * koff + w * (STEPS * 32) + 8 * fq;
            const bf16_t* ap = A + (size_t)(MP + 16 * rg + fr) * lda + p * koff + w * (STEPS * 32) + 8 * fq;
            constexpr int NB = (STEPS + UB - 1) / UB;
            bf16x8 af[2][UB], wf[2][UB][4];
#define SK_LOAD(b_, s0_) do { _Pragma("unroll") for (int u = 0; u < UB; ++u) if ((s0_) + u < STEPS) { af[b_][u] = *(const bf16x8*)(ap + ((s0_) + u) * 32); \
                _Pragma("unroll") for (int nt = 0; nt < 4; ++nt) wf[b_][u][nt] = *(const bf16x8*)(wp + (size_t)(16 * nt) * ldb + ((s0_) + u) * 32); } } while (0)
#define SK_MMA(b_, s0_) do { _Pragma("unroll") for (int u = 0; u < UB; ++u) if ((s0_) + u < STEPS) { \
                _Pragma("unroll") for (int nt = 0; nt < 4; ++nt) acc[p][nt] = __builtin_amdgcn_mfma_f32_16x16x32_bf16(wf[b_][u][nt], af[b_][u], acc[p][nt], 0, 0, 0); } } while (0)
            SK_LOAD(0, 0);
#pragma unroll
            for (int b = 0; b < NB; ++b) {
                if (b + 1 < NB) { if ((b & 1) == 0) SK_LOAD(1, (b + 1) * UB); else SK_LOAD(0, (b + 1) * UB); }
                if ((b & 1) == 0) SK_MMA(0, b * UB); else SK_MMA(1, b * UB);
            }
#undef SK_LOAD
#undef SK_MMA
        }
#pragma unroll
        for (int p = 0; p < NPARTS; ++p)
#pragma unroll
            for (int nt = 0; nt < 4; ++nt) red[((w * NPARTS + p) * 4 + nt) * 64 + lane] = acc[p][nt];
        __syncthreads();
        f32x4 o = (f32x4){0.f, 0.f, 0.f, 0.f};
        if (w < 4) {
            f32x4 a2[NPARTS];
#pragma unroll
            for (int p = 0; p < NPARTS; ++p) { a2[p] = (f32x4){0.f, 0.f, 0.f, 0.f};
#pragma unroll
                for (int w2 = 0; w2 < 8; ++w2) a2[p] += red[((w2 * NPARTS + p) * 4 + w) * 64 + lane]; }
            const int row = MP + 16 * rg + fr, c0 = 64 * cg + 16 * w + 4 * fq;
            o = E(row, c0, a2);
            float s = (o[0] * o[0] + o[1] * o[1]) + (o[2] * o[2] + o[3] * o[3]);
            s += __shfl_xor(s, 16); s += __shfl_xor(s, 32);
            if (fq == 0) sred[w * 16 + fr] = s;
        }
        __syncthreads();
        if constexpr (FINAL) {
            float mine = 0.f; if (tid < 16) mine = (sred[tid] + sred[16 + tid]) + (sred[32 + tid] + sred[48 + tid]);
            LAS float* S = sred + 64;
            xchg_rstd(mine, S, 16, ssq + (size_t)(MP + 16 * rg) * 16, cg, 16, cnt + 64 * rg, 16u);
            if (w < 4) { const int row = MP + 16 * rg + fr, c0 = 64 * cg + 16 * w + 4 * fq; const f32x4 g4 = *(const f32x4*)(gain + c0); *(f32x4*)(out + (size_t)row * D + c0) = o * S[fr] * g4; }
        } else {
            if (ssq && tid < 16) ssq[(size_t)(MP + 16 * rg + tid) * 16 + cg] = (sred[tid] + sred[16 + tid]) + (sred[32 + tid] + sred[48 + tid]);
        }
        __syncthreads();
    }
}
__device__ __forceinline__ u32x2 pack4(const f32x4 v) { return (u32x2){cvtpk(v[0], v[1]), cvtpk(v[2], v[3])}; }
__device__ __forceinline__ f32x4 unpack4(const u32x2 w) { return (f32x4){bflo(w.x), bfhi(w.x), bflo(w.y), bfhi(w.y)}; }
template <bool BASE_BF16, bool OUT_F32, bool OUT_BF16> struct EpiResidual {
    const void* base; float* outf; bf16_t* outb; float scale;
    __device__ __forceinline__ f32x4 operator()(int row, int c0, const f32x4 (&acc)[1]) const {
        const size_t off = (size_t)row * D + c0;
        f32x4 b;
        if (BASE_BF16) b = unpack4(*(const u32x2*)((const bf16_t*)base + off)); else b = *(const f32x4*)((const float*)base + (off - (size_t)MP * D));
        const f32x4 v = b + acc[0] * scale;
        if (OUT_F32) *(f32x4*)(outf + off) = v;
        if (OUT_BF16) *(u32x2*)(outb + off) = pack4(v);
        return v;
    }
};
struct EpiMerge {
    bf16_t* G;
    __device__ __forceinline__ f32x4 operator()(int row, int c0, const f32x4 (&acc)[2]) const {
        bf16_t* pt = G + (size_t)row * 2048 + c0;
        const f32x4 rho = unpack4(*(const u32x2*)pt), sgb = unpack4(*(const u32x2*)(pt + 1024));
        const f32x4 m = sgb * (rho * acc[0] + acc[1]);
        *(u32x2*)pt = pack4(m);
        return m;
    }
};
}

__global__ void __launch_bounds__(NTHREADS, 2) fwd_kernel(Params P) {
    extern __shared__ __attribute__((aligned(16))) unsigned char lds_raw[];
    LAS unsigned char* lds = (LAS unsigned char*)lds_raw;
    volatile LAS unsigned* MISC = (volatile LAS unsigned*)(lds + MISC_OFF);
    const int tid = threadIdx.x, lane = tid & 63; const int wave = __builtin_amdgcn_readfirstlane(tid >> 6);
    const int G = gridDim.x, bx = blockIdx.x;
    unsigned char* ws = P.ws; float* out = P.out; unsigned char* outb = (unsigned char*)P.out;
    for (int u = tid; u < (LDS_BYTES - RING_BYTES) / 4; u += NTHREADS) ((LAS unsigned*)(lds + RING_BYTES))[u] = 0u;
    __syncthreads();
    const bool use_bar = (P.ph_hi - P.ph_lo) > 1;
    XcdBarrier bar; bar.bar = (unsigned*)(ws + WS_CTL); bar.x = 0; bar.st = nullptr;
    if (use_bar) bar = xcd_barrier_post((unsigned*)(ws + WS_CTL), MISC + 8);
    const int lo = P.ph_lo, hi = P.ph_hi;
#ifndef PHASE_MASK
#define PHASE_MASK 0xFFF
#endif
#define IN(k) (((PHASE_MASK >> (k)) & 1) && lo <= (k) && (k) < hi)
#define SEAM(k) do { if (IN(k) && IN((k) + 1)) xcd_barrier(bar); } while (0)
    float* ssq0 = (float*)(ws + WS_SSQ); float* ssq1 = (float*)(ws + WS_SSQ + SSQ_STRIDE); float* ssq2 = (float*)(ws + WS_SSQ + 2 * SSQ_STRIDE); float* ssq3 = (float*)(ws + WS_SSQ + 3 * SSQ_STRIDE);
    float* GA = (float*)(ws + WS_GA); float* DV = (float*)(ws + WS_DV);
    bf16_t* XA = (bf16_t*)(ws + WS_XA); bf16_t* QK = (bf16_t*)(ws + WS_QK); bf16_t* Vb = (bf16_t*)(ws + WS_V); bf16_t* Gb = (bf16_t*)(ws + WS_G); bf16_t* AB = (bf16_t*)(ws + WS_AB);
    bf16_t* SKV = (bf16_t*)(ws + WS_SKV); bf16_t* Hb = (bf16_t*)(ws + WS_H); float* X2F = (float*)(ws + WS_AB);
    bf16_t* Wup1 = (bf16_t*)(outb + OW_UP1); bf16_t* Wdn1 = (bf16_t*)(outb + OW_DN1); bf16_t* Win = (bf16_t*)(outb + OW_IN); bf16_t* Wbr = (bf16_t*)(outb + OW_BR);
    bf16_t* Wout = (bf16_t*)(outb + OW_OUT); bf16_t* Wup2 = (bf16_t*)(outb + OW_UP2); bf16_t* Wdn2 = (bf16_t*)(ws + WS_WDN2);
    float* DS = (float*)(outb + O_DS);
    const int gw = bx * NWAVES + wave, NGW = G * NWAVES;

#define CONVERT_LIST(LIST, first_, stride_) convert_list<LIST>((first_), (stride_), P, (LAS float*)(lds + wave * 16384), lane)
#define CONVERT_ON_LIGHT(LIST, nwg_) do { const int rem_ = (nwg_) % G; const int nl_ = rem_ ? G - rem_ : G, lc_ = rem_ ? bx - rem_ : bx; \
        if (lc_ >= 0) CONVERT_LIST(LIST, lc_ * NWAVES + wave, nl_ * NWAVES); } while (0)
    const bool split_conv = (lo == 0 && hi == 12);
    if (IN(0)) {
        CONVERT_LIST(0, gw, NGW);
        if (!split_conv) { CONVERT_LIST(1, gw, NGW); CONVERT_LIST(2, gw, NGW); CONVERT_LIST(3, gw, NGW); }
        {
            f32x4 v[2][4], vn[2][4];
            auto xrow = [&](int m) -> const f32x4* { const float* xr = (m < MP) ? P.in[0] + (size_t)m * D : P.in[1] + (size_t)(m - MP) * D; return (const f32x4*)xr + lane; };
            int m0 = 2 * gw;
            if (m0 < M) {
#pragma unroll
                for (int q = 0; q < 2; ++q) { const f32x4* xv = xrow(m0 + q);
#pragma unroll
                    for (int j = 0; j < 4; ++j) v[q][j] = xv[64 * j]; }
            }
            for (; m0 < M; m0 += 2 * NGW) {
                const int mn = m0 + 2 * NGW; const bool more = mn < M;
                if (more) {
#pragma unroll
                    for (int q = 0; q < 2; ++q) { const f32x4* xv = xrow(mn + q);
#pragma unroll
                        for (int j = 0; j < 4; ++j) vn[q][j] = xv[64 * j]; }
                }
                float sq[2];
#pragma unroll
                for (int q = 0; q < 2; ++q) { float s2 = 0.f;
#pragma unroll
                    for (int j = 0; j < 4; ++j) s2 += (v[q][j][0] * v[q][j][0] + v[q][j][1] * v[q][j][1]) + (v[q][j][2] * v[q][j][2] + v[q][j][3] * v[q][j][3]);
                    sq[q] = wave_sum(s2); }
#pragma unroll
                for (int q = 0; q < 2; ++q) { const int m = m0 + q; u32x2* o8 = (u32x2*)(XA + (size_t)m * D) + lane;
#pragma unroll
                    for (int j = 0; j < 4; ++j) o8[64 * j] = (u32x2){cvtpk(v[q][j][0], v[q][j][1]), cvtpk(v[q][j][2], v[q][j][3])};
                    if (lane == 0) ssq0[(size_t)m * 16] = __builtin_amdgcn_rsqf(sq[q] * (1.0f / D) + EPS); }
                if (more) {
#pragma unroll
                    for (int q = 0; q < 2; ++q)
#pragma unroll
                        for (int j = 0; j < 4; ++j) v[q][j] = vn[q][j];
                }
            }
        }
    }
    SEAM(0);
    LAS float* rtab = (LAS float*)(lds + RING_BYTES + 2048);
#define RSTD_TABLE_FILL(S_, ssq_, DIRECT_) do { \
        const int rr_ = tid & 255, uh_ = tid >> 8; f32x4 tv_[4][4]; bool ok_[4];     \
        _Pragma("unroll") for (int j_ = 0; j_ < 4; ++j_) { pg8::Unit u_; ok_[j_] = (S_).next(2 * j_ + uh_, u_); const float* p_ = (ssq_) + (size_t)((ok_[j_] ? u_.pm : 0) * 256 + rr_) * 16; \
            _Pragma("unroll") for (int q_ = 0; q_ < ((DIRECT_) ? 1 : 4); ++q_) tv_[j_][q_] = *(const f32x4*)(p_ + 4 * q_); } \
        _Pragma("unroll") for (int j_ = 0; j_ < 4; ++j_) { float r_; \
            if (DIRECT_) r_ = tv_[j_][0][0]; \
            else { const f32x4 a_ = tv_[j_][0], b_ = tv_[j_][1], c_ = tv_[j_][2], d_ = tv_[j_][3]; \
                   const float s_ = ((a_[0] + a_[1]) + (a_[2] + a_[3])) + ((b_[0] + b_[1]) + (b_[2] + b_[3])) + ((c_[0] + c_[1]) + (c_[2] + c_[3])) + ((d_[0] + d_[1]) + (d_[2] + d_[3])); \
                   r_ = __builtin_amdgcn_rsqf(s_ * (1.0f / D) + EPS); } \
            if (ok_[j_]) rtab[(2 * j_ + uh_) * 256 + rr_] = r_; } \
        __syncthreads(); } while (0)
    if (IN(1)) {
        pg8::Gemm g{XA, Wup1, D, D, D, 0}; pg8::Sched S; S.init(M, NUP, G, bx, 0);
        RSTD_TABLE_FILL(S, ssq0, true);
        pg8::EpiSwiglu E{Hb, rtab};
        pg8::gemm_phase(lds, g, S, E);
        if (split_conv) CONVERT_ON_LIGHT(1, (M / 256) * (NUP / 256));
    }
    SEAM(1);
    const bool stagger = (G == 256);
    const bool sk_early = stagger && ((bx >> 3) & 1) == 0;
    const int sk_piece = stagger ? (((bx >> 3) & 15) * 16 + 2 * (bx & 7) + (bx >> 7)) : bx;
    if (IN(2)) {
        pg8::Gemm g{Hb, Wdn1, FF, FF, FF, 0}; pg8::Sched S; S.init(MP, D, G, bx, 0);
        pg8::EpiResidual<true, false, true> E{XA, nullptr, nullptr, XA, ssq1, 0.5f};
        skinny::EpiResidual<true, false, true> Es{XA, nullptr, XA, 0.5f};
        if (sk_early) skinny::phase<1, FF / 256, false>(lds, Hb, FF, Wdn1, FF, 0, ssq1, G, sk_piece, Es);
        pg8::gemm_phase(lds, g, S, E);
        if (!sk_early) skinny::phase<1, FF / 256, false>(lds, Hb, FF, Wdn1, FF, 0, ssq1, G, sk_piece, Es);
    }
    SEAM(2);
    if (IN(3)) {
        pg8::Gemm g{XA, Win, D, D, D, 0}; pg8::Sched S; S.init(M, NIN_V, G, bx, 0);
        RSTD_TABLE_FILL(S, ssq1, false);
        pg8::EpiIn E{QK, Vb, Gb, AB, SKV, GA, rtab, P.in[13], P.in[14], out};
        pg8::gemm_phase(lds, g, S, E);
        if (split_conv) CONVERT_ON_LIGHT(2, (M / 256) * (NIN_V / 256));
    }
    SEAM(3);
    if (IN(4)) {
#ifndef P4_SKIP_GLA
#ifndef P4_SKIP_GLA_A
#if defined(PROBE_GLAA)
        for (int it = bx; it < 240; it += G) { const int bh = it / 15, sc = it % 15, b = bh >> 2, hd = bh & 3;
            gla::span<false, false>(lds, b * SEQ + sc * 256, 4, 64, hd, QK, Vb, AB, GA, P.in[10], P.in[11], P.in[12], nullptr, DS + (size_t)it * 32768, DV + (size_t)it * 128); }
#endif
        for (int it = bx; it < 240; it += G) { const int bh = it / 15, sc = it % 15, b = bh >> 2, hd = bh & 3;
            gla::span<false, false>(lds, b * SEQ + sc * 256, 4, 64, hd, QK, Vb, AB, GA, P.in[10], P.in[11], P.in[12], nullptr, DS + (size_t)it * 32768, DV + (size_t)it * 128); }
#endif
#ifndef P4_SKIP_GLA_S
        const int ss0 = G == 256 ? (bx >= 240 ? 2 * (bx - 240) : bx >= 208 ? 32 + (bx - 208) : 64) : G - 1 - bx;
        const int ssn = G == 256 ? (bx >= 240 ? ss0 + 2 : ss0 + 1) : 64, sst = G == 256 ? 1 : G;
        for (int s = ss0; s < ssn && s < 64; s += sst) { const int db = s >> 2, hd = s & 3;
            gla::span<true, true>(lds, MP + db * 16, 1, 16, hd, QK, Vb, AB, GA, P.in[10], P.in[11], P.in[12], P.in[4] + (size_t)s * 32768, out + OUT_GS + (size_t)s * 32768, nullptr); }
#endif
#endif
#ifndef P4_SKIP_SWA
#if defined(PROBE_SWA)
        swa::phase(lds, bx, G, AB, (bf16_t*)(outb + 53 * MiB), SKV, P.in[2], P.in[3], P.in[15], P.in[16]);
#endif
        swa::phase(lds, bx, G, AB, nullptr, SKV, P.in[2], P.in[3], P.in[15], P.in[16]);
#endif
    }
    SEAM(4);
    if (IN(5)) {
        for (int gid = bx * NTHREADS + tid; gid < 16 * 8192; gid += G * NTHREADS) {
            const int bh = gid >> 13, e = gid & 8191, k = e >> 6;
            f32x4 ds[15]; float dd[15];
#pragma unroll
            for (int j = 0; j < 15; ++j) { ds[j] = *((const f32x4*)(DS + (size_t)(bh * 15 + j) * 32768) + e); dd[j] = DV[(size_t)(bh * 15 + j) * 128 + k]; }
            f32x4 Sv = (f32x4){0.f, 0.f, 0.f, 0.f};
#pragma unroll
            for (int j = 0; j < 15; ++j) { Sv = Sv * dd[j] + ds[j]; *((f32x4*)(DS + (size_t)(bh * 15 + j) * 32768) + e) = Sv; }
        }
    }
    SEAM(5);
    if (IN(6)) {
#if defined(PROBE_GLAC)
        for (int it = bx; it < 256; it += G) { const int bh = it >> 4, sc = it & 15, b = bh >> 2, hd = bh & 3;
            gla::span<true, false>(lds, b * SEQ + sc * 256, 4, 64, hd, QK, Vb, AB, GA, P.in[10], P.in[11], P.in[12], sc ? DS + (size_t)(bh * 15 + sc - 1) * 32768 : nullptr, nullptr, nullptr, (bf16_t*)(outb + 53 * MiB)); }
#endif
        for (int it = bx; it < 256; it += G) { const int bh = it >> 4, sc = it & 15, b = bh >> 2, hd = bh & 3;
            gla::span<true, false>(lds, b * SEQ + sc * 256, 4, 64, hd, QK, Vb, AB, GA, P.in[10], P.in[11], P.in[12], sc ? DS + (size_t)(bh * 15 + sc - 1) * 32768 : nullptr,
                            sc == 15 ? out + OUT_GP + (size_t)bh * 32768 : nullptr, nullptr); }
    }
    SEAM(6);
    if (IN(7)) {
        pg8::Gemm g{AB, Wbr, 2048, 2048, D, 1024}; pg8::Sched S; S.init(MP, D, G, bx, 1);
        pg8::EpiMerge E{Gb, Gb, 0x7fffffff};
        skinny::EpiMerge Es{Gb};
        if (sk_early) skinny::phase<2, D / 256, false>(lds, AB, 2048, Wbr, 2048, 1024, nullptr, G, sk_piece, Es);
        pg8::gemm_phase(lds, g, S, E);
        if (!sk_early) skinny::phase<2, D / 256, false>(lds, AB, 2048, Wbr, 2048, 1024, nullptr, G, sk_piece, Es);
    }
    SEAM(7);
    if (IN(8)) {
        pg8::Gemm g{Gb, Wout, 2048, D, D, 0}; pg8::Sched S; S.init(MP, D, G, bx, 0);
        pg8::EpiResidual<true, false, true> E{XA, nullptr, nullptr, QK, ssq2, 1.0f};
        skinny::EpiResidual<true, false, true> Es{XA, nullptr, QK, 1.0f};
        if (sk_early) skinny::phase<1, D / 256, false>(lds, Gb, 2048, Wout, D, 0, ssq2, G, sk_piece, Es);
        pg8::gemm_phase(lds, g, S, E);
        if (!sk_early) skinny::phase<1, D / 256, false>(lds, Gb, 2048, Wout, D, 0, ssq2, G, sk_piece, Es);
    }
    SEAM(8);
    if (IN(9)) {
        pg8::Gemm g{QK, Wup2, D, D, D, 0}; pg8::Sched S; S.init(M, NUP, G, bx, 0);
        RSTD_TABLE_FILL(S, ssq2, false);
        pg8::EpiSwiglu E{Hb, rtab};
        pg8::gemm_phase(lds, g, S, E);
        if (split_conv) CONVERT_ON_LIGHT(3, (M / 256) * (NUP / 256));
    }
    SEAM(9);
    const bool fuse_final = (G == 256) && IN(10) && IN(11);
    if (IN(10)) {
        pg8::Gemm g{Hb, Wdn2, FF, FF, FF, 0}; pg8::Sched S; S.init(MP, D, G, bx, 0);
        unsigned* xcnt = (unsigned*)(ws + WS_CTL) + 4096;
        if (fuse_final) {
            pg8::EpiFinal E{QK, out + OUT_Y, P.in[22], ssq3, xcnt, 0.5f};
            skinny::EpiResidual<true, false, false> Es{QK, nullptr, nullptr, 0.5f};
            if (sk_early) skinny::phase<1, FF / 256, true>(lds, Hb, FF, Wdn2, FF, 0, ssq3, G, sk_piece, Es, P.in[22], out + OUT_Y, xcnt + 64 * 64);
            pg8::gemm_phase(lds, g, S, E);
            if (!sk_early) skinny::phase<1, FF / 256, true>(lds, Hb, FF, Wdn2, FF, 0, ssq3, G, sk_piece, Es, P.in[22], out + OUT_Y, xcnt + 64 * 64);
        } else {
            pg8::EpiResidual<true, true, false> E{QK, nullptr, X2F, nullptr, ssq3, 0.5f};
            pg8::gemm_phase(lds, g, S, E);
            skinny::EpiResidual<true, true, false> Es{QK, X2F, nullptr, 0.5f};
            skinny::phase<1, FF / 256, false>(lds, Hb, FF, Wdn2, FF, 0, ssq3, G, bx, Es);
        }
    }
    if (!fuse_final) SEAM(10);
    if (IN(11) && !fuse_final) {
        const float* fn = P.in[22];
        for (int m = gw; m < M; m += NGW) {
            const float rs = row_rstd(ssq3, m);
            const f32x4* xv = (const f32x4*)(X2F + (size_t)m * D) + lane; f32x4* yv = (f32x4*)(out + OUT_Y + (size_t)m * D) + lane;
#pragma unroll
            for (int j = 0; j < 4; ++j) { const f32x4 g4 = *((const f32x4*)fn + lane + 64 * j); yv[64 * j] = xv[64 * j] * rs * g4; }
        }
    }
#undef IN
#undef SEAM
}

#ifndef N_LAUNCHES
#define N_LAUNCHES 1
#endif
extern "C" void kernel_launch(void* const* d_in, const int* in_sizes, int n_in, void* d_out, int out_size, void* d_ws, size_t ws_size, hipStream_t stream) {
    static int grid = 0;
    if (grid == 0) {
        if (n_in != 23 || ws_size < WS_END) { fprintf(stderr, "kernel_launch: unexpected inputs (n_in %d, ws %zu)\n", n_in, ws_size); grid = -1; return; }
        int dev = 0, cus = 0;
        if (hipGetDevice(&dev) != hipSuccess || hipDeviceGetAttribute(&cus, hipDeviceAttributeMultiprocessorCount, dev) != hipSuccess) { grid = -1; return; }
        if (hipFuncSetAttribute((const void*)fwd_kernel, hipFuncAttributeMaxDynamicSharedMemorySize, LDS_BYTES) != hipSuccess) { fprintf(stderr, "kernel_launch: hipFuncSetAttribute failed\n"); grid = -1; return; }
        (void)hipGetLastError();
        grid = cus;
    }
    if (grid < 0) return;
    (void)hipMemsetAsync((char*)d_ws + WS_CTL, 0, CTL_ZERO_BYTES, stream);
    Params p{};
    for (int i = 0; i < 23; ++i) p.in[i] = (const float*)d_in[i];
    p.out = (float*)d_out; p.ws = (unsigned char*)d_ws;
    if (N_LAUNCHES == 1) { p.ph_lo = 0; p.ph_hi = 12; hipLaunchKernelGGL(fwd_kernel, dim3(grid), dim3(NTHREADS), LDS_BYTES, stream, p); }
    else for (int k = 0; k < 12; ++k) { p.ph_lo = k; p.ph_hi = k + 1; hipLaunchKernelGGL(fwd_kernel, dim3(grid), dim3(NTHREADS), LDS_BYTES, stream, p); }
}
```

Before: 1.039 ms.

## Retune GLA span, SWA softmax masking, skinny GEMM loads and convert ordering

Several unrelated changes land together. The gate epilogue now computes both sigmoids with one shared reciprocal. SWA folds the validity mask into the MFMA accumulator init and packs the bias add and exp into float2 ops. The GLA span remaps threads so the forget-gate projection runs as an fp32 MFMA with a shuffle-based prefix scan, caches head_norm in LDS, and defers each chunk's output normalization to the next iteration to overlap it with the following chunk. The skinny GEMM switches to contiguous per-lane loads with a ds_bpermute reshuffle, and the split conversions move ahead of the GEMM phases with extra barriers. The aim is less ALU, memory-latency and synchronization overhead, at the cost of extra permutes, barriers and register pressure.

```diff
diff --git a/kernel.hip b/kernel.hip
--- a/kernel.hip
+++ b/kernel.hip
@@ -271,9 +271,10 @@
                 bf16_t* dst = G + (size_t)row * 2048 + (pn - 18) * 128 + cpos;
                 f32x4 r0, r1, s0, s1;
                 _Pragma("unroll") for (int e = 0; e < 4; ++e) {
-                    const float ea0 = fast_exp(-v[0][0][e]), ea1 = fast_exp(-v[0][1][e]), eb0 = fast_exp(-v[1][0][e]), eb1 = fast_exp(-v[1][1][e]);
-                    s0[e] = __builtin_amdgcn_rcpf(1.f + eb0); s1[e] = __builtin_amdgcn_rcpf(1.f + eb1);
-                    r0[e] = (1.f + eb0) * __builtin_amdgcn_rcpf(1.f + ea0); r1[e] = (1.f + eb1) * __builtin_amdgcn_rcpf(1.f + ea1);
+                    const float pa0 = 1.f + fast_exp(fminf(-v[0][0][e], 40.f)), pa1 = 1.f + fast_exp(fminf(-v[0][1][e], 40.f)), pb0 = 1.f + fast_exp(fminf(-v[1][0][e], 40.f)), pb1 = 1.f + fast_exp(fminf(-v[1][1][e], 40.f));
+                    const float q0 = __builtin_amdgcn_rcpf(pa0 * pb0), q1 = __builtin_amdgcn_rcpf(pa1 * pb1);
+                    s0[e] = pa0 * q0; s1[e] = pa1 * q1;
+                    r0[e] = pb0 * (pb0 * q0); r1[e] = pb1 * (pb1 * q1);
                 }
                 *(u32x4*)dst = pack8(r0, r1); *(u32x4*)(dst + 1024) = pack8(s0, s1);
             })
@@ -630,12 +631,15 @@
         for (int s = 0; s < 4; ++s) qf[s] = qn[s];
         if (k + 1 < cnt) { const Item tn = decode(item_of(k + 1)); fetch(tn, SKV, cache_k, cache_v, kw, vw); SWA_QFETCH(tn); }
         if (active) {
+            const unsigned vm = (kvmax >= 192 ? 0xffffffu : ((1u << (kvmax >> 3)) - 1u)) & ~((1u << (kvmin >> 3)) - 1u);
             f32x16 sc[6];
             {
                 const LAS bf16_t* krp = opq(Ks + r * KST + 8 * h);
 #pragma unroll
                 for (int blk = 0; blk < 6; ++blk) {
-                    f32x16 a = {0.f, 0.f, 0.f, 0.f, 0.f, 0.f, 0.f, 0.f, 0.f, 0.f, 0.f, 0.f, 0.f, 0.f, 0.f, 0.f};
+                    f32x16 a;
+#pragma unroll
+                    for (int i = 0; i < 16; ++i) a[i] = ((vm >> (4 * blk + (i >> 2))) & 1u) ? 0.f : -1e30f;
 #pragma unroll
                     for (int s = 0; s < 4; ++s) { const bf16x8 kf = *(const LAS bf16x8*)(krp + (32 * blk) * KST + 16 * s); a = MFMA32(kf, qf[s], a); }
                     sc[blk] = a;
@@ -643,26 +647,32 @@
             }
             const float sink = tbl[g * 256 + 255];
             const LAS float* tb = opq(tbl + g * 256 + 63 - tq + 4 * h);
-            const unsigned vm = (kvmax >= 192 ? 0xffffffu : ((1u << (kvmax >> 3)) - 1u)) & ~((1u << (kvmin >> 3)) - 1u);
+            typedef float f32x2 __attribute__((ext_vector_type(2)));
             float mx = sink;
 #pragma unroll
             for (int blk = 0; blk < 6; ++blk) {
 #pragma unroll
-                for (int i = 0; i < 16; ++i) { const float v = sc[blk][i] + tb[32 * blk + (i & 3) + 8 * (i >> 2)]; sc[blk][i] = v; mx = fmaxf(mx, v); }
+                for (int q4 = 0; q4 < 4; ++q4) {
+                    const LAS float* tp = tb + 32 * blk + 8 * q4;
+                    f32x2 a = (f32x2){sc[blk][4 * q4], sc[blk][4 * q4 + 1]} + (f32x2){tp[0], tp[1]};
+                    f32x2 b = (f32x2){sc[blk][4 * q4 + 2], sc[blk][4 * q4 + 3]} + (f32x2){tp[2], tp[3]};
+                    sc[blk][4 * q4] = a[0]; sc[blk][4 * q4 + 1] = a[1]; sc[blk][4 * q4 + 2] = b[0]; sc[blk][4 * q4 + 3] = b[1];
+                    mx = fmaxf(fmaxf(mx, a[0]), a[1]); mx = fmaxf(fmaxf(mx, b[0]), b[1]);
+                }
                 __builtin_amdgcn_sched_barrier(0);
             }
             mx = fmaxf(mx, __shfl_xor(mx, 32));
-            float l = 0.f;
+            const f32x2 nm = (f32x2){-mx, -mx};
+            f32x2 l2 = (f32x2){0.f, 0.f};
 #pragma unroll
             for (int blk = 0; blk < 6; ++blk)
 #pragma unroll
-                for (int q4 = 0; q4 < 4; ++q4) {
-                    const float vf = (float)((vm >> (4 * blk + q4)) & 1u);
-                    float ps = 0.f;
-#pragma unroll
-                    for (int e = 0; e < 4; ++e) { const float p = __builtin_amdgcn_exp2f(sc[blk][4 * q4 + e] - mx) * vf; sc[blk][4 * q4 + e] = p; ps += p; }
-                    l += ps;
-                }
+                for (int q2 = 0; q2 < 8; ++q2) {
+                    const f32x2 a = (f32x2){sc[blk][2 * q2], sc[blk][2 * q2 + 1]} + nm;
+                    const f32x2 pe = (f32x2){__builtin_amdgcn_exp2f(a[0]), __builtin_amdgcn_exp2f(a[1])};
+                    sc[blk][2 * q2] = pe[0]; sc[blk][2 * q2 + 1] = pe[1]; l2 += pe;
+                }
+            float l = l2[0] + l2[1];
             l += __shfl_xor(l, 32);
             l += __builtin_amdgcn_exp2f(sink - mx);
             const float inv = 1.0f / l;
@@ -708,7 +718,7 @@
 namespace gla {
 constexpr int QST = 136, TST = 72, VST = 288;
 constexpr int OFF_QS = 0, OFF_KS = OFF_QS + 64 * QST * 2, OFF_KDT = OFF_KS + 64 * QST * 2, OFF_A = OFF_KDT + 128 * TST * 2, OFF_VS = OFF_A + 64 * TST * 2;
-constexpr int OFF_GA = OFF_VS + 64 * VST * 2, OFF_EB = OFF_GA + 16 * 68 * 4, OFF_CS = OFF_EB + 512, OFF_PART = OFF_CS + 2048, LDS_USED = OFF_PART + 2048;
+constexpr int OFF_GA = OFF_VS + 64 * VST * 2, OFF_EB = OFF_GA + 16 * 68 * 4, OFF_CS = OFF_EB + 512, OFF_PART = OFF_CS + 2048, OFF_HN = OFF_PART + 2048, LDS_USED = OFF_HN + 1024;
 static_assert(LDS_USED <= RING_BYTES && (OFF_VS % 16) == 0, "gla lds");
 typedef short v4i16_t __attribute__((ext_vector_type(4)));
 __device__ __forceinline__ s16x4 tr16(const LAS bf16_t* p) { return __builtin_bit_cast(s16x4, __builtin_amdgcn_ds_read_tr16_b64_v4i16((LAS v4i16_t*)p)); }
@@ -718,29 +728,18 @@
 __device__ __forceinline__ void span(LAS unsigned char* lds, int row0, int nch, int nvalid_, int hd, const bf16_t* QK, const bf16_t* V, bf16_t* AB, const float* GA,
                                      const float* w_alpha, const float* b_alpha, const float* head_norm, const float* S0, float* Sout, float* Dout, bf16_t* dummy = nullptr) {
     const int tid = threadIdx.x, lane = tid & 63, r = lane & 31, h = lane >> 5; const int w = __builtin_amdgcn_readfirstlane(tid >> 6);
-    const int kk = tid & 127, tg = tid >> 7;
+    const int kt = w & 3, tt = w >> 2, kk = 32 * kt + r;
     const int nvalid = PARTIAL ? nvalid_ : 64;
     LAS bf16_t* QS = (LAS bf16_t*)(lds + OFF_QS); LAS bf16_t* KS = (LAS bf16_t*)(lds + OFF_KS); LAS bf16_t* KdT = (LAS bf16_t*)(lds + OFF_KDT); LAS bf16_t* Ab = (LAS bf16_t*)(lds + OFF_A);
     LAS bf16_t* VS = (LAS bf16_t*)(lds + OFF_VS); LAS float* GAs = (LAS float*)(lds + OFF_GA); LAS float* EB = (LAS float*)(lds + OFF_EB); LAS float* CS = (LAS float*)(lds + OFF_CS);
     LAS float* PART = (LAS float*)(lds + OFF_PART);
-    float wal[16];
-#pragma unroll
-    for (int i = 0; i < 16; ++i) wal[i] = w_alpha[i * 512 + hd * 128 + kk];
+    float wal[8];
+#pragma unroll
+    for (int i = 0; i < 8; ++i) wal[i] = w_alpha[(2 * i + h) * 512 + hd * 128 + kk];
     const float bal = b_alpha[hd * 128 + kk];
     f32x16 Sacc[4];
-    if (FULL && S0) {
-        const float* s0p = S0 + (size_t)(4 * h) * 256 + 32 * w + r;
-#pragma unroll
-        for (int kb = 0; kb < 4; ++kb)
-#pragma unroll
-            for (int i = 0; i < 16; ++i) Sacc[kb][i] = s0p[(32 * kb + (i & 3) + 8 * (i >> 2)) * 256];
-    } else {
-#pragma unroll
-        for (int kb = 0; kb < 4; ++kb)
-#pragma unroll
-            for (int i = 0; i < 16; ++i) Sacc[kb][i] = 0.f;
-    }
     float dsum = 0.f;
+    if (FULL && tid < 256) ((LAS float*)(lds + OFF_HN))[tid] = head_norm[tid];
     f32x4 raw_ga; u32x4 raw_k[2], raw_q[2];
     const int nv1 = nvalid - 1;
     const u32x4 z4 = (u32x4){0u, 0u, 0u, 0u};
@@ -755,6 +754,35 @@
     GLA_FETCH_KG(0);
     asm volatile("" :: "v"(raw_ga), "v"(raw_k[0]), "v"(raw_k[1]));
     if (FULL) asm volatile("" :: "v"(raw_q[0]), "v"(raw_q[1]));
+    if (FULL && S0) {
+        const float* s0p = S0 + (size_t)(4 * h) * 256 + 32 * w + r;
+#pragma unroll
+        for (int kb = 0; kb < 4; ++kb)
+#pragma unroll
+            for (int i = 0; i < 16; ++i) Sacc[kb][i] = s0p[(32 * kb + (i & 3) + 8 * (i >> 2)) * 256];
+    } else {
+#pragma unroll
+        for (int kb = 0; kb < 4; ++kb)
+#pragma unroll
+            for (int i = 0; i < 16; ++i) Sacc[kb][i] = 0.f;
+    }
+    f32x16 oT[2]; u32x2 grv[2][4];
+    const LAS float* hn_r = opq((LAS float*)(lds + OFF_HN) + 32 * w + 4 * h);
+    LAS float* part_p = opq(PART + r);
+#define GLA_S6(crow_) do { \
+        _Pragma("unroll") for (int tb = 0; tb < 2; ++tb) { \
+            float tot = 0.f; \
+            _Pragma("unroll") for (int w2 = 0; w2 < 8; ++w2) tot += part_p[w2 * 64 + 32 * tb]; \
+            const float rs = __builtin_amdgcn_rsqf(tot * (1.0f / 256.0f) + EPS); \
+            if (32 * tb + r < nvalid) { \
+                bf16_t* gp = (dummy ? dummy + (size_t)(((crow_) + 32 * tb) & 2047) * 2048 : AB + (size_t)((crow_) + 32 * tb) * 2048) + hd * 256 + 32 * w + (unsigned)(r * 2048 + 4 * h); \
+                _Pragma("unroll") for (int q4 = 0; q4 < 4; ++q4) { \
+                    const f32x4 g4 = (f32x4){bflo(grv[tb][q4].x), bfhi(grv[tb][q4].x), bflo(grv[tb][q4].y), bfhi(grv[tb][q4].y)}; \
+                    f32x4 y; \
+                    const f32x4 hn4 = *(const LAS f32x4*)(hn_r + 8 * q4); \
+                    _Pragma("unroll") for (int e = 0; e < 4; ++e) y[e] = oT[tb][4 * q4 + e] * rs * hn4[e] * siluf_(g4[e]); \
+                    *(u32x2*)(gp + 8 * q4) = (u32x2){cvtpk(y[0], y[1]), cvtpk(y[2], y[3])}; \
+                } } } } while (0)
     for (int c = 0; c < nch; ++c) {
         const int crow0 = row0 + 64 * c;
         if (tid < 256) { LAS float* gp_ = GAs + ((tid & 3) * 4) * 68 + (tid >> 2); gp_[0] = raw_ga[0]; gp_[68] = raw_ga[1]; gp_[136] = raw_ga[2]; gp_[204] = raw_ga[3]; }
@@ -766,45 +794,58 @@
         u32x4 raw_v[4];
         GLA_FETCH_QV(c);
         __syncthreads();
-        float bc[16]; float run = 0.f;
-        const LAS float* ga_r = opq(GAs + 16 * tg);
-        LAS float* cs_p = opq(CS + kk);
-#pragma unroll
-        for (int j = 0; j < 16; ++j) bc[j] = bal;
-#pragma unroll
-        for (int r2 = 0; r2 < 16; ++r2)
-#pragma unroll
-            for (int q4 = 0; q4 < 4; ++q4) { const f32x4 gq = *(const LAS f32x4*)(ga_r + r2 * 68 + q4 * 4);
-#pragma unroll
-                for (int e = 0; e < 4; ++e) bc[4 * q4 + e] += gq[e] * wal[r2]; }
-#pragma unroll
-        for (int j = 0; j < 16; ++j) { float la = log_sigmoid(bc[j]) * 0.0625f; if (PARTIAL) la = (16 * tg + j < nvalid) ? la : 0.f; run += la; bc[j] = run; }
-        cs_p[tg * 128] = run;
+        if (FULL && c > 0) GLA_S6(crow0 - 64);
+        float bc[16];
+        {
+            f32x16 bacc;
+#pragma unroll
+            for (int i = 0; i < 16; ++i) bacc[i] = bal;
+            const LAS float* ga_r = opq(GAs + h * 68 + 32 * tt + r);
+#pragma unroll
+            for (int s = 0; s < 8; ++s) bacc = __builtin_amdgcn_mfma_f32_32x32x2f32(ga_r[2 * s * 68], wal[s], bacc, 0, 0, 0);
+            float sg[4], pg[4];
+#pragma unroll
+            for (int g2 = 0; g2 < 4; ++g2) { float s4 = 0.f;
+#pragma unroll
+                for (int e = 0; e < 4; ++e) { float la = log_sigmoid(bacc[4 * g2 + e]) * 0.0625f; if (PARTIAL) la = (32 * tt + 8 * g2 + 4 * h + e < nvalid) ? la : 0.f; bc[4 * g2 + e] = la; s4 += la; }
+                sg[g2] = s4; }
+#pragma unroll
+            for (int g2 = 0; g2 < 4; ++g2) pg[g2] = __shfl_xor(sg[g2], 32);
+            float pre = 0.f;
+#pragma unroll
+            for (int g2 = 0; g2 < 4; ++g2) { float run = pre + (h ? pg[g2] : 0.f);
+#pragma unroll
+                for (int e = 0; e < 4; ++e) { run += bc[4 * g2 + e]; bc[4 * g2 + e] = run; }
+                pre += sg[g2] + pg[g2]; }
+            if (h == 0) CS[tt * 128 + kk] = pre;
+        }
         __syncthreads();
-        float offs = 0.f, blast = 0.f;
-#pragma unroll
-        for (int g2 = 0; g2 < 4; ++g2) { const float cs = cs_p[g2 * 128]; blast += cs; if (g2 < tg) offs += cs; }
+        const float offs = tt ? CS[kk] : 0.f, blast = CS[kk] + CS[128 + kk];
         const float eblast = fast_exp(blast);
-        if (tg == 0) { EB[kk] = eblast; dsum += blast; }
+        if (tt == 0 && h == 0) { EB[kk] = eblast; dsum += blast; }
         {
-            LAS bf16_t* qs_e = opq(QS + (16 * tg) * QST + kk); LAS bf16_t* ks_e = qs_e + 64 * QST;
-            LAS bf16_t* kdt_w = opq(KdT + kk * TST + 16 * tg);
-            unsigned kdw[8];
-#pragma unroll
-            for (int j = 0; j < 16; j += 2) {
-                const float b0 = bc[j] + offs, b1 = bc[j + 1] + offs;
-                const float k0 = bf2f(ks_e[j * QST]), k1 = bf2f(ks_e[(j + 1) * QST]);
-                const float e0 = fast_exp(b0), e1 = fast_exp(b1), r0 = __builtin_amdgcn_rcpf(e0), r1 = __builtin_amdgcn_rcpf(e1);
-                const float kt0 = k0 * r0, kt1 = k1 * r1;
-                kdw[j >> 1] = cvtpk(kt0 * eblast, kt1 * eblast);
-                if (FULL) {
-                    const float q0 = bf2f(qs_e[j * QST]), q1 = bf2f(qs_e[(j + 1) * QST]);
-                    qs_e[j * QST] = f2bf(q0 * e0); qs_e[(j + 1) * QST] = f2bf(q1 * e1);
-                    ks_e[j * QST] = f2bf(kt0); ks_e[(j + 1) * QST] = f2bf(kt1);
-                }
-            }
-            *(LAS u32x4*)(kdt_w) = (u32x4){kdw[0], kdw[1], kdw[2], kdw[3]};
-            *(LAS u32x4*)(kdt_w + 8) = (u32x4){kdw[4], kdw[5], kdw[6], kdw[7]};
+            LAS bf16_t* qs_e = opq(QS + (32 * tt + 4 * h) * QST + kk); LAS bf16_t* ks_e = qs_e + 64 * QST;
+            LAS bf16_t* kdt_w = opq(KdT + kk * TST + 32 * tt + 4 * h);
+#pragma unroll
+            for (int g2 = 0; g2 < 4; ++g2) {
+                unsigned kdw[2];
+#pragma unroll
+                for (int e = 0; e < 4; e += 2) {
+                    const int j = 4 * g2 + e, t0 = 8 * g2 + e;
+                    const float b0 = bc[j] + offs, b1 = bc[j + 1] + offs;
+                    const float k0 = bf2f(ks_e[t0 * QST]), k1 = bf2f(ks_e[(t0 + 1) * QST]);
+                    float e0 = 0.f, e1 = 0.f, r0, r1;
+                    if (FULL) { e0 = fast_exp(b0); e1 = fast_exp(b1); r0 = __builtin_amdgcn_rcpf(e0); r1 = __builtin_amdgcn_rcpf(e1); } else { r0 = fast_exp(-b0); r1 = fast_exp(-b1); }
+                    const float kt0 = k0 * r0, kt1 = k1 * r1;
+                    kdw[e >> 1] = cvtpk(kt0 * eblast, kt1 * eblast);
+                    if (FULL) {
+                        const float q0 = bf2f(qs_e[t0 * QST]), q1 = bf2f(qs_e[(t0 + 1) * QST]);
+                        qs_e[t0 * QST] = f2bf(q0 * e0); qs_e[(t0 + 1) * QST] = f2bf(q1 * e1);
+                        ks_e[t0 * QST] = f2bf(kt0); ks_e[(t0 + 1) * QST] = f2bf(kt1);
+                    }
+                }
+                *(LAS u32x2*)(kdt_w + 8 * g2) = (u32x2){kdw[0], kdw[1]};
+            }
         }
         {
             LAS bf16_t* vs_st = opq(VS + (tid >> 5) * VST + (tid & 31) * 8);
@@ -813,7 +854,6 @@
         }
         if (c + 1 < nch) GLA_FETCH_KG(c + 1);
         __syncthreads();
-        f32x16 oT[2]; u32x2 grv[2][4]; f32x4 hn[4];
         bf16x8 vfr[4];
         if (FULL) {
             if (w < 3) {
@@ -861,8 +901,6 @@
             for (int tb = 0; tb < 2; ++tb)
 #pragma unroll
                 for (int q4 = 0; q4 < 4; ++q4) grv[tb][q4] = *(const u32x2*)(AB + (size_t)crow0 * 2048 + hd * 256 + 32 * w + 8 * q4 + (unsigned)(min(32 * tb + r, nv1) * 2048 + 4 * h));
-#pragma unroll
-            for (int q4 = 0; q4 < 4; ++q4) hn[q4] = *(const f32x4*)(head_norm + 32 * w + 4 * h + 8 * q4);
             const LAS bf16_t* ab_r = opq(Ab + r * TST + 8 * h);
 #pragma unroll
             for (int tb = 0; tb < 2; ++tb)
@@ -896,7 +934,6 @@
             }
             __builtin_amdgcn_sched_barrier(0);
         }
-        LAS float* part_p = opq(PART + r);
         if (FULL) {
 #pragma unroll
             for (int tb = 0; tb < 2; ++tb) { float p = 0.f;
@@ -906,27 +943,9 @@
                 if (h == 0) part_p[w * 64 + 32 * tb] = p; }
         }
         __syncthreads();
-        if (FULL) {
-#pragma unroll
-            for (int tb = 0; tb < 2; ++tb) {
-                float tot = 0.f;
-#pragma unroll
-                for (int w2 = 0; w2 < 8; ++w2) tot += part_p[w2 * 64 + 32 * tb];
-                const float rs = __builtin_amdgcn_rsqf(tot * (1.0f / 256.0f) + EPS);
-                if (32 * tb + r < nvalid) {
-                    bf16_t* gp = (dummy ? dummy + (size_t)((crow0 + 32 * tb) & 2047) * 2048 : AB + (size_t)(crow0 + 32 * tb) * 2048) + hd * 256 + 32 * w + (unsigned)(r * 2048 + 4 * h);
-#pragma unroll
-                    for (int q4 = 0; q4 < 4; ++q4) {
-                        const f32x4 g4 = (f32x4){bflo(grv[tb][q4].x), bfhi(grv[tb][q4].x), bflo(grv[tb][q4].y), bfhi(grv[tb][q4].y)};
-                        f32x4 y;
-#pragma unroll
-                        for (int e = 0; e < 4; ++e) y[e] = oT[tb][4 * q4 + e] * rs * hn[q4][e] * siluf_(g4[e]);
-                        *(u32x2*)(gp + 8 * q4) = (u32x2){cvtpk(y[0], y[1]), cvtpk(y[2], y[3])};
-                    }
-                }
-            }
-        }
-    }
+    }
+    if (FULL) GLA_S6(row0 + 64 * (nch - 1));
+#undef GLA_S6
 #undef GLA_FETCH_KG
 #undef GLA_FETCH_QV
     if (Sout) {
@@ -935,7 +954,7 @@
 #pragma unroll
             for (int i = 0; i < 16; ++i) Sout[(size_t)(32 * kb + crow(i, h)) * 256 + 32 * w + r] = Sacc[kb][i];
     }
-    if (!FULL && tg == 0) Dout[kk] = fast_exp(dsum);
+    if (!FULL && tt == 0 && h == 0) Dout[kk] = fast_exp(dsum);
     __syncthreads();
 }
 }
@@ -943,10 +962,17 @@
 
 namespace skinny {
 typedef float f32x4v __attribute__((ext_vector_type(4)));
+__device__ __forceinline__ bf16x8 sk_perm(const bf16x8 v, int pidx) {
+    const u32x4 r = __builtin_bit_cast(u32x4, v); u32x4 o;
+    o.x = (unsigned)__builtin_amdgcn_ds_bpermute(pidx, (int)r.x); o.y = (unsigned)__builtin_amdgcn_ds_bpermute(pidx, (int)r.y);
+    o.z = (unsigned)__builtin_amdgcn_ds_bpermute(pidx, (int)r.z); o.w = (unsigned)__builtin_amdgcn_ds_bpermute(pidx, (int)r.w);
+    return __builtin_bit_cast(bf16x8, o);
+}
 template <int NPARTS, int STEPS  , bool FINAL, class Epi>
 __device__ __forceinline__ void phase(LAS unsigned char* lds, const bf16_t* A, int lda, const bf16_t* Bt, int ldb, int koff, float* ssq, int G, int bx, const Epi& E,
                                       const float* gain = nullptr, float* out = nullptr, unsigned* cnt = nullptr) {
     const int tid = threadIdx.x, lane = tid & 63, fr = lane & 15, fq = lane >> 4; const int w = __builtin_amdgcn_readfirstlane(tid >> 6);
+    const int pidx = 4 * (4 * (lane & 15) + (lane >> 4));
     LAS f32x4* red = (LAS f32x4*)lds;
     LAS float* sred = (LAS float*)(lds + 8 * NPARTS * 4 * 64 * 16);
     constexpr int UB = STEPS > 4 ? 4 : STEPS;
@@ -957,14 +983,14 @@
         for (int p = 0; p < NPARTS; ++p) {
 #pragma unroll
             for (int nt = 0; nt < 4; ++nt) acc[p][nt] = (f32x4){0.f, 0.f, 0.f, 0.f};
-            const bf16_t* wp = Bt + (size_t)(64 * cg + fr) * ldb + p * koff + w * (STEPS * 32) + 8 * fq;
-            const bf16_t* ap = A + (size_t)(MP + 16 * rg + fr) * lda + p * koff + w * (STEPS * 32) + 8 * fq;
+            const bf16_t* wp = Bt + (size_t)(64 * cg + (lane >> 2)) * ldb + p * koff + w * (STEPS * 32) + 8 * (lane & 3);
+            const bf16_t* ap = A + (size_t)(MP + 16 * rg + (lane >> 2)) * lda + p * koff + w * (STEPS * 32) + 8 * (lane & 3);
             constexpr int NB = (STEPS + UB - 1) / UB;
             bf16x8 af[2][UB], wf[2][UB][4];
 #define SK_LOAD(b_, s0_) do { _Pragma("unroll") for (int u = 0; u < UB; ++u) if ((s0_) + u < STEPS) { af[b_][u] = *(const bf16x8*)(ap + ((s0_) + u) * 32); \
                 _Pragma("unroll") for (int nt = 0; nt < 4; ++nt) wf[b_][u][nt] = *(const bf16x8*)(wp + (size_t)(16 * nt) * ldb + ((s0_) + u) * 32); } } while (0)
-#define SK_MMA(b_, s0_) do { _Pragma("unroll") for (int u = 0; u < UB; ++u) if ((s0_) + u < STEPS) { \
-                _Pragma("unroll") for (int nt = 0; nt < 4; ++nt) acc[p][nt] = __builtin_amdgcn_mfma_f32_16x16x32_bf16(wf[b_][u][nt], af[b_][u], acc[p][nt], 0, 0, 0); } } while (0)
+#define SK_MMA(b_, s0_) do { _Pragma("unroll") for (int u = 0; u < UB; ++u) if ((s0_) + u < STEPS) { const bf16x8 afp = sk_perm(af[b_][u], pidx); \
+                _Pragma("unroll") for (int nt = 0; nt < 4; ++nt) acc[p][nt] = __builtin_amdgcn_mfma_f32_16x16x32_bf16(sk_perm(wf[b_][u][nt], pidx), afp, acc[p][nt], 0, 0, 0); } } while (0)
             SK_LOAD(0, 0);
 #pragma unroll
             for (int b = 0; b < NB; ++b) {
@@ -1119,8 +1145,8 @@
         pg8::Gemm g{XA, Wup1, D, D, D, 0}; pg8::Sched S; S.init(M, NUP, G, bx, 0);
         RSTD_TABLE_FILL(S, ssq0, true);
         pg8::EpiSwiglu E{Hb, rtab};
+        if (split_conv) { CONVERT_ON_LIGHT(1, (M / 256) * (NUP / 256)); __syncthreads(); }
         pg8::gemm_phase(lds, g, S, E);
-        if (split_conv) CONVERT_ON_LIGHT(1, (M / 256) * (NUP / 256));
     }
     SEAM(1);
     const bool stagger = (G == 256);
@@ -1139,8 +1165,8 @@
         pg8::Gemm g{XA, Win, D, D, D, 0}; pg8::Sched S; S.init(M, NIN_V, G, bx, 0);
         RSTD_TABLE_FILL(S, ssq1, false);
         pg8::EpiIn E{QK, Vb, Gb, AB, SKV, GA, rtab, P.in[13], P.in[14], out};
+        if (split_conv) { CONVERT_ON_LIGHT(2, (M / 256) * (NIN_V / 256)); __syncthreads(); }
         pg8::gemm_phase(lds, g, S, E);
-        if (split_conv) CONVERT_ON_LIGHT(2, (M / 256) * (NIN_V / 256));
     }
     SEAM(3);
     if (IN(4)) {
@@ -1212,8 +1238,8 @@
         pg8::Gemm g{QK, Wup2, D, D, D, 0}; pg8::Sched S; S.init(M, NUP, G, bx, 0);
         RSTD_TABLE_FILL(S, ssq2, false);
         pg8::EpiSwiglu E{Hb, rtab};
+        if (split_conv) { CONVERT_ON_LIGHT(3, (M / 256) * (NUP / 256)); __syncthreads(); }
         pg8::gemm_phase(lds, g, S, E);
-        if (split_conv) CONVERT_ON_LIGHT(3, (M / 256) * (NUP / 256));
     }
     SEAM(9);
     const bool fuse_final = (G == 256) && IN(10) && IN(11);
@@ -1225,7 +1251,8 @@
             skinny::EpiResidual<true, false, false> Es{QK, nullptr, nullptr, 0.5f};
             if (sk_early) skinny::phase<1, FF / 256, true>(lds, Hb, FF, Wdn2, FF, 0, ssq3, G, sk_piece, Es, P.in[22], out + OUT_Y, xcnt + 64 * 64);
             pg8::gemm_phase(lds, g, S, E);
-            if (!sk_early) skinny::phase<1, FF / 256, true>(lds, Hb, FF, Wdn2, FF, 0, ssq3, G, sk_piece, Es, P.in[22], out + OUT_Y, xcnt + 64 * 64);
+            if (!sk_early) { __syncthreads();
+                skinny::phase<1, FF / 256, true>(lds, Hb, FF, Wdn2, FF, 0, ssq3, G, sk_piece, Es, P.in[22], out + OUT_Y, xcnt + 64 * 64); }
         } else {
             pg8::EpiResidual<true, true, false> E{QK, nullptr, X2F, nullptr, ssq3, 0.5f};
             pg8::gemm_phase(lds, g, S, E);
```

Measured after the change: 1.004 ms. 1.03x faster.
